# Performance work log

Hardware: AMD Instinct MI355X
Metric: run time of the kernel (lower is better)

## Reference

```python
"""One inference step of a 2-layer hybrid streaming encoder trunk (chunk-causal, CHUNK=64).

Layer 0: short gated convolution mixer (LFM2 style) + SwiGLU FFN.
Layer 1: chunked band attention with clipped relative-position bias (U2 style) + SwiGLU FFN.
Every sub-layer is sandwich-normalised: x = x + RMSNorm_post(f(RMSNorm_pre(x))).

Inputs:
  x_prompt  (BATCH, SEQ, D_MODEL)        first SEQ frames of BATCH new streams (positions 0..SEQ-1)
  x_sample  (DEC_BATCH, DEC_SEQ, D_MODEL) next DEC_SEQ frames of DEC_BATCH running streams (positions PAST_LEN..)
  state_conv (N_CONV_LAYERS, DEC_BATCH, CONV_WIDTH-1, D_MODEL)  last 2 conv-input rows per stream
  cache_k, cache_v (N_ATTN_LAYERS, DEC_BATCH, min(BAND_PAST, PAST_LEN), N_HEADS, HEAD_DIM)
      K/V rows of the newest frames the chunk band can still read
  followed by all weights.

Output tuple:
  y_prompt            (BATCH, SEQ, D_MODEL)
  y_sample            (DEC_BATCH, DEC_SEQ, D_MODEL)
  new_state_conv_p    (N_CONV_LAYERS, BATCH, CONV_WIDTH-1, D_MODEL)   last 2 conv-input rows of the prompt
  new_state_conv_s    (N_CONV_LAYERS, DEC_BATCH, CONV_WIDTH-1, D_MODEL) updated conv buffer of the sample group
  new_cache_k_p, new_cache_v_p (N_ATTN_LAYERS, BATCH, min(BAND_PAST, SEQ), N_HEADS, HEAD_DIM)
  new_cache_k_s, new_cache_v_s (N_ATTN_LAYERS, DEC_BATCH, DEC_SEQ, N_HEADS, HEAD_DIM)  new K/V rows
"""
import jax, jax.numpy as jnp
from jax import lax

D_MODEL = 1024
BATCH = 32
SEQ = 2048
DEPTH = 2
DEC_BATCH = 32
DEC_SEQ = 32
PAST_LEN = 1024

CHUNK = 64
N_MIXERS = 2
N_CONV_LAYERS = (DEPTH + 1) // 2
N_ATTN_LAYERS = DEPTH // 2
CONV_WIDTH = 3
N_HEADS = 16
HEAD_DIM = D_MODEL // N_HEADS
PAST_CHUNKS = 8
BAND_PAST = PAST_CHUNKS * CHUNK
BAND = BAND_PAST + CHUNK
MAX_REL_DIST = 128
D_FF = ((8 * D_MODEL + 3 * 256 - 1) // (3 * 256)) * 256
NORM_EPS = 1e-6
NEG_INF = -1e30


def rmsnorm(x, g):
    xf = x.astype(jnp.float32)
    inv = lax.rsqrt(jnp.mean(xf * xf, axis=-1, keepdims=True) + NORM_EPS)
    return (xf * inv * g.astype(jnp.float32)).astype(x.dtype)


def swiglu_ffn(h, w_gate_up, w_down):
    g, u = jnp.split(h @ w_gate_up, 2, axis=-1)
    return (jax.nn.silu(g) * u) @ w_down


def short_conv_mixer(h, conv_buf, w_in, conv_w, w_out):
    b_gate, c_gate, xh = jnp.split(h @ w_in, 3, axis=-1)
    u = c_gate * xh
    u_ext = jnp.concatenate([conv_buf, u], axis=1)
    T = u.shape[1]
    y = conv_w[0] * u_ext[:, 0:T]
    for tap in range(1, CONV_WIDTH):
        y = y + conv_w[tap] * u_ext[:, tap:tap + T]
    out = (b_gate * y) @ w_out
    return out, u_ext[:, -(CONV_WIDTH - 1):]


def _qkv(h, w_qkv):
    B, T, _ = h.shape
    q, k, v = jnp.split(h @ w_qkv, 3, axis=-1)
    shp = (B, T, N_HEADS, HEAD_DIM)
    return q.reshape(shp), k.reshape(shp), v.reshape(shp)


def _rel_bias(table, q_pos, k_pos):
    rel = jnp.clip(q_pos[:, None] - k_pos[None, :], -MAX_REL_DIST, MAX_REL_DIST) + MAX_REL_DIST
    return table[:, rel].astype(jnp.float32)


def _attend(q, k, v, bias, valid):
    s = jnp.einsum('bqhd,bkhd->bhqk', q, k).astype(jnp.float32) * (HEAD_DIM ** -0.5) + bias
    s = jnp.where(valid, s, NEG_INF)
    p = jax.nn.softmax(s, axis=-1)
    return jnp.einsum('bhqk,bkhd->bqhd', p.astype(v.dtype), v)


def chunk_attention_prompt(h, w_qkv, w_o, table):
    B, S, _ = h.shape
    nc = S // CHUNK
    q, k, v = _qkv(h, w_qkv)
    q_chunks = q.reshape(B, nc, CHUNK, N_HEADS, HEAD_DIM)
    pad = ((0, 0), (BAND_PAST, 0), (0, 0), (0, 0))
    k_pad = jnp.pad(k, pad)
    v_pad = jnp.pad(v, pad)
    band_pos = jnp.arange(BAND)
    bias = _rel_bias(table, jnp.arange(CHUNK) + BAND_PAST, band_pos)

    def one_chunk(c):
        q_c = lax.dynamic_index_in_dim(q_chunks, c, axis=1, keepdims=False)
        k_c = lax.dynamic_slice_in_dim(k_pad, c * CHUNK, BAND, axis=1)
        v_c = lax.dynamic_slice_in_dim(v_pad, c * CHUNK, BAND, axis=1)
        valid = (c * CHUNK - BAND_PAST + band_pos) >= 0
        return _attend(q_c, k_c, v_c, bias, valid)

    o = lax.map(one_chunk, jnp.arange(nc))
    o = jnp.moveaxis(o, 0, 1).reshape(B, S, D_MODEL)
    rows = min(BAND_PAST, S)
    return o @ w_o, k[:, S - rows:], v[:, S - rows:]


def chunk_attention_sample(h, cache_k, cache_v, w_qkv, w_o, table):
    B, T, _ = h.shape
    R = cache_k.shape[1]
    q, k, v = _qkv(h, w_qkv)
    k_all = jnp.concatenate([cache_k, k], axis=1)
    v_all = jnp.concatenate([cache_v, v], axis=1)
    bias = _rel_bias(table, R + jnp.arange(T), jnp.arange(R + T))
    o = _attend(q, k_all, v_all, bias, True).reshape(B, T, D_MODEL)
    return o @ w_o, k, v


def setup_inputs(seed: int = 0) -> dict:
    key = jax.random.key(seed)
    ks = jax.random.split(key, 20)
    f32 = jnp.float32

    def nrm(k, shape, scale):
        return jax.random.normal(k, shape, f32) * scale

    kv_rows = min(BAND_PAST, PAST_LEN)
    d_inv = D_MODEL ** -0.5
    return {
        'x_prompt': nrm(ks[0], (BATCH, SEQ, D_MODEL), 1.0),
        'x_sample': nrm(ks[1], (DEC_BATCH, DEC_SEQ, D_MODEL), 1.0),
        'state_conv': nrm(ks[2], (N_CONV_LAYERS, DEC_BATCH, CONV_WIDTH - 1, D_MODEL), 1.0),
        'cache_k': nrm(ks[3], (N_ATTN_LAYERS, DEC_BATCH, kv_rows, N_HEADS, HEAD_DIM), 1.0),
        'cache_v': nrm(ks[4], (N_ATTN_LAYERS, DEC_BATCH, kv_rows, N_HEADS, HEAD_DIM), 1.0),
        'conv_w_in': nrm(ks[5], (N_CONV_LAYERS, D_MODEL, 3 * D_MODEL), d_inv),
        'conv_kernel': nrm(ks[6], (N_CONV_LAYERS, CONV_WIDTH, D_MODEL), CONV_WIDTH ** -0.5),
        'conv_w_out': nrm(ks[7], (N_CONV_LAYERS, D_MODEL, D_MODEL), d_inv),
        'attn_w_qkv': nrm(ks[8], (N_ATTN_LAYERS, D_MODEL, 3 * D_MODEL), d_inv),
        'attn_w_o': nrm(ks[9], (N_ATTN_LAYERS, D_MODEL, D_MODEL), d_inv),
        'attn_rel_bias': nrm(ks[10], (N_ATTN_LAYERS, N_HEADS, 2 * MAX_REL_DIST + 1), 0.5),
        'norm_mix_pre': 1.0 + nrm(ks[11], (DEPTH, D_MODEL), 0.05),
        'norm_mix_post': 1.0 + nrm(ks[12], (DEPTH, D_MODEL), 0.05),
        'norm_ffn_pre': 1.0 + nrm(ks[13], (DEPTH, D_MODEL), 0.05),
        'norm_ffn_post': 1.0 + nrm(ks[14], (DEPTH, D_MODEL), 0.05),
        'ffn_w_gate_up': nrm(ks[15], (DEPTH, D_MODEL, 2 * D_FF), d_inv),
        'ffn_w_down': nrm(ks[16], (DEPTH, D_FF, D_MODEL), D_FF ** -0.5),
    }


def reference(x_prompt, x_sample, state_conv, cache_k, cache_v, conv_w_in, conv_kernel, conv_w_out,
              attn_w_qkv, attn_w_o, attn_rel_bias, norm_mix_pre, norm_mix_post, norm_ffn_pre,
              norm_ffn_post, ffn_w_gate_up, ffn_w_down):
    xp, xs = x_prompt, x_sample
    conv_p, conv_s, kp_l, vp_l, ks_l, vs_l = [], [], [], [], [], []
    for i in range(DEPTH):
        j = i // N_MIXERS
        hp = rmsnorm(xp, norm_mix_pre[i])
        hs = rmsnorm(xs, norm_mix_pre[i])
        if i % N_MIXERS == 0:
            zero_buf = jnp.zeros((xp.shape[0], CONV_WIDTH - 1, D_MODEL), xp.dtype)
            mp, bp = short_conv_mixer(hp, zero_buf, conv_w_in[j], conv_kernel[j], conv_w_out[j])
            ms, bs = short_conv_mixer(hs, state_conv[j], conv_w_in[j], conv_kernel[j], conv_w_out[j])
            conv_p.append(bp)
            conv_s.append(bs)
        else:
            mp, kp, vp = chunk_attention_prompt(hp, attn_w_qkv[j], attn_w_o[j], attn_rel_bias[j])
            ms, kn, vn = chunk_attention_sample(hs, cache_k[j], cache_v[j], attn_w_qkv[j], attn_w_o[j],
                                                attn_rel_bias[j])
            kp_l.append(kp)
            vp_l.append(vp)
            ks_l.append(kn)
            vs_l.append(vn)
        xp = xp + rmsnorm(mp, norm_mix_post[i])
        xs = xs + rmsnorm(ms, norm_mix_post[i])
        fp = swiglu_ffn(rmsnorm(xp, norm_ffn_pre[i]), ffn_w_gate_up[i], ffn_w_down[i])
        fs = swiglu_ffn(rmsnorm(xs, norm_ffn_pre[i]), ffn_w_gate_up[i], ffn_w_down[i])
        xp = xp + rmsnorm(fp, norm_ffn_post[i])
        xs = xs + rmsnorm(fs, norm_ffn_post[i])
    return (xp, xs, jnp.stack(conv_p), jnp.stack(conv_s), jnp.stack(kp_l), jnp.stack(vp_l),
            jnp.stack(ks_l), jnp.stack(vs_l))
```

## Files before the change

### kernel.hip

```cpp
#include <hip/hip_runtime.h>
#include <hip/hip_cooperative_groups.h>
#include <cstdio>
#include <cstdint>
namespace cg = cooperative_groups;
namespace pg8 {
#define PG8_LAS __attribute__((address_space(3)))
typedef unsigned short bf16_t;
typedef short bf16x8 __attribute__((ext_vector_type(8)));
typedef float f32x4 __attribute__((ext_vector_type(4)));
typedef unsigned u32x4 __attribute__((ext_vector_type(4)));
constexpr int BM = 256, BK = 64, HALF = 128, HTB = HALF * BK * 2  , STAGE_BYTES = 8 * HTB, NXCD = 8, WGM = 8;

__host__ __device__ __forceinline__ int lds_byte(int r, int c) { const int st = (r >> 4) * 2 + (c >> 5), rr = r & 15, cc = c & 31, ob = rr * 64 + cc * 2; return st * 1024 + (ob ^ (((ob >> 9) & 1) << 5)); }
__host__ __device__ __forceinline__ void stage_rc(int b, int& R, int& C) { const int st = b / 1024, sb = b % 1024, swz = sb ^ (((sb >> 9) & 1) << 5); R = (st >> 1) * 16 + swz / 64; C = (st & 1) * 32 + (swz % 64) / 2; }
__host__ __device__ __forceinline__ int perm32(int rho) { const int n = rho >> 4, i = rho & 15; return 8 * (i >> 2) + 4 * n + (i & 3); }

struct Unit { int pm, pn; int kb; };
struct Gemm { const bf16_t* A; const bf16_t* Bt; int M, N, K; int ld; };

struct StaticOrder {
    int nM, nN, nwg, G, c;
    __host__ __device__ void init(int M, int N, int G_, int c_) { nM = M / BM; nN = N / BM; nwg = nM * nN; G = G_; c = c_; }
    __host__ __device__ bool next(int i, Unit& u) const {
        const long L = (long)i * G + c; if (L >= nwg) return false;
        int wgid = (int)L; { const int q = nwg / NXCD, r = nwg % NXCD, xcd = wgid % NXCD, off = wgid / NXCD; wgid = (xcd < r ? xcd * (q + 1) : r * (q + 1) + (xcd - r) * q) + off; }
        const int nig = WGM * nN, gid = wgid / nig, fm = gid * WGM, gsz = (nM - fm) < WGM ? (nM - fm) : WGM;
        u.pm = fm + ((wgid % nig) % gsz); u.pn = (wgid % nig) / gsz; u.kb = 0; return true;
    }
    __device__ __forceinline__ void a_ready(const Unit&) const {}
    __device__ __forceinline__ void done(const Unit&) const {}
};

__device__ __forceinline__ unsigned cvt_pk_bf16(float lo, float hi) { unsigned r; asm volatile("v_cvt_pk_bf16_f32 %0, %1, %2" : "=v"(r) : "v"(lo), "v"(hi)); return r; }
typedef float f32x2 __attribute__((ext_vector_type(2)));
__device__ __forceinline__ f32x2 gelu_pk(f32x2 v) {
    const f32x2 av = __builtin_elementwise_abs(v), d = av * 0.2316418882f + 1.0f;
    f32x2 t; t.x = __builtin_amdgcn_rcpf(d.x); t.y = __builtin_amdgcn_rcpf(d.y);
    f32x2 q = t * 0.5307027145f + (-0.7265760135f); q = q * t + 0.7107068705f; q = q * t + (-0.142248368f); q = q * t + 0.127414796f; q = q * t;
    const f32x2 s = (v * v) * (-0.72134752044f);
    f32x2 e; e.x = __builtin_amdgcn_exp2f(s.x); e.y = __builtin_amdgcn_exp2f(s.y);
    const f32x2 m = v * (q * e), r = v - m;
    f32x2 o; o.x = v.x < 0.f ? m.x : r.x; o.y = v.y < 0.f ? m.y : r.y; return o;
}

template <int ACT  > struct EpiBf16 {
    static constexpr bool PERM = true, AFTER_DRAIN = false; static_assert(ACT == 0 || ACT == 1, "EpiBf16: ACT is 0 (none) or 1 (gelu_pk)");
    bf16_t* O; int ldc; const float* bias; int split_cols; size_t split_stride; float scale0;
    __device__ __forceinline__ void operator()(const f32x4 (&acc)[2][2][4][2], const Unit& u, int wr, int wc, int fr, int fq) const {
        const int row0 = u.pm * BM + wr * 64 + fr; int colt = u.pn * BM; bf16_t* base = O;
        float sc = 1.f; if (split_cols) { const int t = colt / split_cols; base += (size_t)t * split_stride; colt -= t * split_cols; if (t == 0) sc = scale0; }
        const int col0 = colt + wc * 32 + 8 * fq, bcol0 = u.pn * BM + wc * 32 + 8 * fq;
        f32x4 bv[2][2];
#pragma unroll
        for (int bj = 0; bj < 2; ++bj)
#pragma unroll
            for (int n = 0; n < 2; ++n) bv[bj][n] = bias ? *(const f32x4*)(bias + bcol0 + bj * HALF + 4 * n) : (f32x4){0.f, 0.f, 0.f, 0.f};
#pragma unroll
        for (int ai = 0; ai < 2; ++ai)
#pragma unroll
            for (int m = 0; m < 4; ++m) { bf16_t* rowp = base + (size_t)(row0 + ai * HALF + m * 16) * ldc + col0;
#pragma unroll
                for (int bj = 0; bj < 2; ++bj) { f32x4 v0 = acc[ai][bj][m][0] + bv[bj][0], v1 = acc[ai][bj][m][1] + bv[bj][1];
                    if (ACT == 1) { f32x2 a = gelu_pk((f32x2){v0[0], v0[1]}), b = gelu_pk((f32x2){v0[2], v0[3]}), c = gelu_pk((f32x2){v1[0], v1[1]}), d = gelu_pk((f32x2){v1[2], v1[3]});
                        v0 = (f32x4){a.x, a.y, b.x, b.y}; v1 = (f32x4){c.x, c.y, d.x, d.y}; }
                    v0 = v0 * sc; v1 = v1 * sc; u32x4 w; w.x = cvt_pk_bf16(v0[0], v0[1]); w.y = cvt_pk_bf16(v0[2], v0[3]); w.z = cvt_pk_bf16(v1[0], v1[1]); w.w = cvt_pk_bf16(v1[2], v1[3]);
                    *(u32x4*)(rowp + bj * HALF) = w; } }
    }
};
template <class Epi, class Sched, bool ALIGN_EPI = false, bool SP2 = false>
__device__ __forceinline__ void gemm_phase(PG8_LAS unsigned char* lds, const Gemm g, const Sched& S, const Epi& E) {
    int tid_ = threadIdx.x; asm volatile("" : "+v"(tid_)); const int tid = tid_, wid = __builtin_amdgcn_readfirstlane(tid >> 6), lane = tid & 63, wr = wid >> 2, wc = wid & 3, fr = lane & 15, fq = lane >> 4;
    const int K = g.ld, nt = g.K / BK;
    unsigned voffA[2], voffB[2];
#pragma unroll
    for (int i = 0; i < 2; ++i) { int R, C; stage_rc(tid * 16 + i * 8192, R, C); const int Rb = Epi::PERM ? ((R & ~31) + perm32(R & 31)) : R;
        voffA[i] = (unsigned)(R * K + C) * 2u; voffB[i] = (unsigned)(Rb * K + C) * 2u; }
    const size_t kstep = (size_t)(BK * 2);
    const size_t hstep = (size_t)HALF * K * 2;
    const size_t tstep = 2 * hstep;
    const unsigned ldsw = (unsigned)wid * 1024u;
    const int aoff = lds_byte(wr * 64 + fr, fq * 8), boff = lds_byte(wc * 32 + fr, fq * 8);
#define PG8_SA(b, h) (((b) * 2 + (h)) * HTB)
#define PG8_SB(b, h) ((4 + (b) * 2 + (h)) * HTB)
#define PG8_STAGE(bufoff, gbase, voff) do { _Pragma("unroll") for (int _i = 0; _i < 2; ++_i) \
        __builtin_amdgcn_global_load_lds((const unsigned*)((const char*)(gbase) + (voff)[_i]), (PG8_LAS unsigned*)(lds + (bufoff) + ldsw + _i * 8192), 16, 0, 0); } while (0)
#define PG8_LDA(dst, b, h) do { _Pragma("unroll") for (int m = 0; m < 4; ++m) _Pragma("unroll") for (int k = 0; k < 2; ++k) dst[m][k] = *(const PG8_LAS bf16x8*)(lds + PG8_SA(b, h) + aoff + m * 2048 + k * 1024); } while (0)
#define PG8_LDB(dst, b, h) do { _Pragma("unroll") for (int n = 0; n < 2; ++n) _Pragma("unroll") for (int k = 0; k < 2; ++k) dst[n][k] = *(const PG8_LAS bf16x8*)(lds + PG8_SB(b, h) + boff + n * 2048 + k * 1024); } while (0)
#define PG8_MMA(ai, bj, At, Bt) do { __builtin_amdgcn_s_setprio(1); _Pragma("unroll") for (int m = 0; m < 4; ++m) _Pragma("unroll") for (int n = 0; n < 2; ++n) _Pragma("unroll") for (int k = 0; k < 2; ++k) \
        acc[ai][bj][m][n] = __builtin_amdgcn_mfma_f32_16x16x32_bf16(Bt[n][k], At[m][k], acc[ai][bj][m][n], 0, 0, 0); __builtin_amdgcn_s_setprio(0); } while (0)
#define PG8_WAIT_V(n) asm volatile("s_waitcnt vmcnt(" #n ")" ::: "memory")
#define PG8_WAIT_L(n) asm volatile("s_waitcnt lgkmcnt(" #n ")" ::: "memory")
#define PG8_BAR __builtin_amdgcn_s_barrier()
#define PG8_SCHED __builtin_amdgcn_sched_barrier(0)
    Unit cur, nxt; int ui = 0;
    if (!S.next(0, cur)) return;
    f32x4 acc[2][2][4][2];
#pragma unroll
    for (int a = 0; a < 2; ++a)
#pragma unroll
        for (int b = 0; b < 2; ++b)
#pragma unroll
            for (int m = 0; m < 4; ++m)
#pragma unroll
                for (int n = 0; n < 2; ++n) acc[a][b][m][n] = (f32x4){0.f, 0.f, 0.f, 0.f};
    bf16x8 At[4][2], B0[2][2], B1[2][2];
    const char* cA = (const char*)g.A + (size_t)cur.pm * tstep + cur.kb; const char* cB = (const char*)g.Bt + (size_t)cur.pn * tstep + cur.kb;
    S.a_ready(cur);
    if constexpr (SP2) {
        PG8_STAGE(PG8_SB(0, 0), cB, voffB); PG8_STAGE(PG8_SB(0, 1), cB + hstep, voffB); PG8_STAGE(PG8_SA(0, 0), cA, voffA); PG8_STAGE(PG8_SA(0, 1), cA + hstep, voffA);
        if (wr == 1) PG8_BAR;
        PG8_WAIT_V(2); PG8_BAR;
        PG8_STAGE(PG8_SB(1, 0), cB + kstep, voffB); PG8_STAGE(PG8_SA(1, 0), cA + kstep, voffA); PG8_STAGE(PG8_SB(1, 1), cB + hstep + kstep, voffB);
        PG8_WAIT_V(6); PG8_BAR;
    } else {
        PG8_STAGE(PG8_SB(0, 0), cB, voffB); PG8_STAGE(PG8_SA(0, 0), cA, voffA); PG8_STAGE(PG8_SB(0, 1), cB + hstep, voffB); PG8_STAGE(PG8_SA(0, 1), cA + hstep, voffA);
        if (wr == 1) PG8_BAR;
        PG8_WAIT_V(4); PG8_BAR;
        PG8_STAGE(PG8_SB(1, 0), cB + kstep, voffB); PG8_STAGE(PG8_SA(1, 0), cA + kstep, voffA); PG8_STAGE(PG8_SB(1, 1), cB + hstep + kstep, voffB);
        PG8_WAIT_V(6); PG8_BAR;
    }
    for (;;) {
        const bool has_next = S.next(ui + 1, nxt);
        const char* nA = has_next ? (const char*)g.A + (size_t)nxt.pm * tstep + nxt.kb : cA; const char* nB = has_next ? (const char*)g.Bt + (size_t)nxt.pn * tstep + nxt.kb : cB;
        for (int t = 0; t < nt; t += 2) {
            const bool last = (t == nt - 2);
            const char* a1 = cA + (size_t)(t + 1) * kstep;
            const char* a2 = last ? nA : cA + (size_t)(t + 2) * kstep; const char* b2 = last ? nB : cB + (size_t)(t + 2) * kstep;
            const char* a3 = a2 + kstep; const char* b3 = b2 + kstep;
            if (last && has_next) S.a_ready(nxt);
            if constexpr (SP2) {
            PG8_LDB(B0, 0, 0); PG8_LDB(B1, 0, 1); PG8_SCHED; PG8_LDA(At, 0, 0); PG8_STAGE(PG8_SA(1, 1), a1 + hstep, voffA);
            PG8_WAIT_V(8); PG8_WAIT_L(0); PG8_BAR; PG8_MMA(0, 0, At, B0); PG8_MMA(0, 1, At, B1); PG8_BAR; PG8_SCHED;
            PG8_LDA(At, 0, 1); PG8_STAGE(PG8_SB(0, 0), b2, voffB); PG8_STAGE(PG8_SB(0, 1), b2 + hstep, voffB); PG8_STAGE(PG8_SA(0, 0), a2, voffA);
            PG8_WAIT_V(8); PG8_WAIT_L(0); PG8_BAR; PG8_MMA(1, 0, At, B0); PG8_MMA(1, 1, At, B1); PG8_BAR; PG8_SCHED;
            PG8_LDB(B0, 1, 0); PG8_LDB(B1, 1, 1); PG8_SCHED; PG8_LDA(At, 1, 0); PG8_STAGE(PG8_SA(0, 1), a2 + hstep, voffA);
            PG8_WAIT_V(8); PG8_WAIT_L(0); PG8_BAR; PG8_MMA(0, 0, At, B0); PG8_MMA(0, 1, At, B1); PG8_BAR; PG8_SCHED;
            PG8_LDA(At, 1, 1); PG8_STAGE(PG8_SB(1, 0), b3, voffB); PG8_STAGE(PG8_SB(1, 1), b3 + hstep, voffB); PG8_STAGE(PG8_SA(1, 0), a3, voffA);
            PG8_WAIT_V(8); PG8_WAIT_L(0); PG8_BAR; PG8_MMA(1, 0, At, B0); PG8_MMA(1, 1, At, B1); PG8_BAR; PG8_SCHED;
            } else {
            PG8_LDB(B0, 0, 0); PG8_SCHED; PG8_LDA(At, 0, 0); PG8_STAGE(PG8_SA(1, 1), a1 + hstep, voffA);
            PG8_WAIT_L(8); PG8_BAR; PG8_WAIT_L(0); PG8_MMA(0, 0, At, B0); PG8_BAR; PG8_SCHED;
            PG8_LDB(B1, 0, 1); PG8_STAGE(PG8_SB(0, 0), b2, voffB);
            PG8_BAR; PG8_WAIT_L(0); PG8_MMA(0, 1, At, B1); PG8_BAR;
            PG8_LDA(At, 0, 1); PG8_STAGE(PG8_SA(0, 0), a2, voffA);
            PG8_BAR; PG8_WAIT_L(0); PG8_MMA(1, 0, At, B0); PG8_BAR; PG8_SCHED;
            PG8_STAGE(PG8_SB(0, 1), b2 + hstep, voffB);
            PG8_WAIT_V(6); PG8_BAR; PG8_MMA(1, 1, At, B1); PG8_BAR;
            PG8_LDB(B0, 1, 0); PG8_SCHED; PG8_LDA(At, 1, 0); PG8_STAGE(PG8_SA(0, 1), a2 + hstep, voffA);
            PG8_WAIT_L(8); PG8_BAR; PG8_WAIT_L(0); PG8_MMA(0, 0, At, B0); PG8_BAR; PG8_SCHED;
            PG8_LDB(B1, 1, 1); PG8_STAGE(PG8_SB(1, 0), b3, voffB);
            PG8_BAR; PG8_WAIT_L(0); PG8_MMA(0, 1, At, B1); PG8_BAR;
            PG8_LDA(At, 1, 1); PG8_STAGE(PG8_SA(1, 0), a3, voffA);
            PG8_BAR; PG8_WAIT_L(0); PG8_MMA(1, 0, At, B0); PG8_BAR; PG8_SCHED;
            PG8_STAGE(PG8_SB(1, 1), b3 + hstep, voffB);
            PG8_WAIT_V(6); PG8_BAR; PG8_MMA(1, 1, At, B1); PG8_BAR;
            }
        }
        if constexpr (ALIGN_EPI) { if (wr == 0) PG8_BAR; }
        if constexpr (!Epi::AFTER_DRAIN) { E(acc, cur, wr, wc, fr, fq); S.done(cur); }
        if (!has_next) break;
#pragma unroll
        for (int a = 0; a < 2; ++a)
#pragma unroll
            for (int b = 0; b < 2; ++b)
#pragma unroll
                for (int m = 0; m < 4; ++m)
#pragma unroll
                    for (int n = 0; n < 2; ++n) acc[a][b][m][n] = (f32x4){0.f, 0.f, 0.f, 0.f};
        cur = nxt; cA = nA; cB = nB; ++ui;
        if constexpr (ALIGN_EPI) { if (wr == 1) PG8_BAR; }
    }
    PG8_WAIT_V(0);
    if constexpr (!ALIGN_EPI) { if (wr == 0) PG8_BAR; }
    PG8_BAR;
    if constexpr (Epi::AFTER_DRAIN) { E.fused(acc, cur, wr, wc, fr, fq, lds, wid, lane); S.done(cur); }
#undef PG8_SA
#undef PG8_SB
#undef PG8_STAGE
#undef PG8_LDA
#undef PG8_LDB
#undef PG8_MMA
#undef PG8_WAIT_V
#undef PG8_WAIT_L
#undef PG8_BAR
#undef PG8_SCHED
}
}

#define LAS __attribute__((address_space(3)))
typedef unsigned short bf16_t;
typedef unsigned u32x4 __attribute__((ext_vector_type(4)));
typedef unsigned u32x2 __attribute__((ext_vector_type(2)));
typedef float f32x4 __attribute__((ext_vector_type(4)));
typedef float f32x16 __attribute__((ext_vector_type(16)));
typedef short bf16x8 __attribute__((ext_vector_type(8)));
typedef short s16x4 __attribute__((ext_vector_type(4)));

constexpr int D = 1024, NB = 32, SEQ = 2048, DB = 32, DS = 32, NH = 16, HD = 64, DFF = 2816;
constexpr int MP = NB * SEQ;
constexpr int MS = DB * DS;
constexpr int M = MP + MS;
constexpr int CROWS = 512;
constexpr float EPS = 1e-6f;
constexpr float LOG2E = 1.4426950408889634f;
constexpr float QSCALE = 0.125f * LOG2E;
constexpr int NWAVES = 8;
#ifndef REP_KVOUT
#define REP_KVOUT 1
#endif
#ifndef REP_SAMPLE
#define REP_SAMPLE 1
#endif
#ifndef REP_PROMPT
#define REP_PROMPT 1
#endif

constexpr size_t O_Y = 0;
constexpr size_t O_CONVP = (size_t)M * D;
constexpr size_t O_CONVS = O_CONVP + 65536;
constexpr size_t O_KP = O_CONVS + 65536;
constexpr size_t O_VP = O_KP + (size_t)NB * CROWS * D;
constexpr size_t O_KS = O_VP + (size_t)NB * CROWS * D;
constexpr size_t O_VS = O_KS + (size_t)MS * D;
constexpr size_t O_END = O_VS + (size_t)MS * D;

constexpr size_t MiB = 1u << 20;
constexpr size_t WS_WIN = 0, WS_WOUT = 6 * MiB, WS_WGU0 = 8 * MiB, WS_WGU1 = 19 * MiB, WS_WD0 = 30 * MiB, WS_WD1 = 30 * MiB + 5632 * 1024,
                 WS_WQKV = 41 * MiB, WS_WO = 47 * MiB, WS_PART = 50 * MiB  , WS_CTL = 120 * MiB;
constexpr size_t WS_XN = 128 * MiB, WS_A = 258 * MiB, WS_B = 388 * MiB, WS_C = 518 * MiB, WS_MO = 648 * MiB, WS_O = 128 * MiB  , WS_XR = 778 * MiB, WS_END = 908 * MiB;

constexpr int LDS_BYTES = 131072 + 8192, MISC_OFF = 131072 + 4096, CW_BAR = 4096  , CTL_BYTES = 65536;

__device__ __forceinline__ float bf2f(unsigned short b) { return __uint_as_float(((unsigned)b) << 16); }
__device__ __forceinline__ float bflo(unsigned w) { return __uint_as_float(w << 16); }
__device__ __forceinline__ float bfhi(unsigned w) { return __uint_as_float(w & 0xffff0000u); }
__device__ __forceinline__ unsigned pk2(float lo, float hi) { return pg8::cvt_pk_bf16(lo, hi); }
__device__ __forceinline__ float wave_sum(float v) {
#pragma unroll
    for (int o = 1; o < 64; o <<= 1) v += __shfl_xor(v, o);
    return v;
}

namespace pg8 {
struct EpiConvIn {
    static constexpr bool PERM = true, AFTER_DRAIN = false;
    bf16_t* Bg; bf16_t* U;
    __device__ __forceinline__ void operator()(const f32x4 (&acc)[2][2][4][2], const Unit& u, int wr, int wc, int fr, int fq) const {
        const int row0 = u.pm * BM + wr * 64 + fr;
        if (u.pn < 4) {
            const int col0 = u.pn * BM + wc * 32 + 8 * fq;
#pragma unroll
            for (int ai = 0; ai < 2; ++ai)
#pragma unroll
                for (int m = 0; m < 4; ++m) { bf16_t* rowp = Bg + (size_t)(row0 + ai * HALF + m * 16) * 1024 + col0;
#pragma unroll
                    for (int bj = 0; bj < 2; ++bj) { const f32x4 v0 = acc[ai][bj][m][0], v1 = acc[ai][bj][m][1];
                        u32x4 w; w.x = cvt_pk_bf16(v0[0], v0[1]); w.y = cvt_pk_bf16(v0[2], v0[3]); w.z = cvt_pk_bf16(v1[0], v1[1]); w.w = cvt_pk_bf16(v1[2], v1[3]);
                        *(u32x4*)(rowp + bj * HALF) = w; } }
        } else {
            const int col0 = (u.pn - 4) * HALF + wc * 32 + 8 * fq;
#pragma unroll
            for (int ai = 0; ai < 2; ++ai)
#pragma unroll
                for (int m = 0; m < 4; ++m) { bf16_t* rowp = U + (size_t)(row0 + ai * HALF + m * 16) * 1024 + col0;
                    const f32x4 v0 = acc[ai][0][m][0] * acc[ai][1][m][0], v1 = acc[ai][0][m][1] * acc[ai][1][m][1];
                    u32x4 w; w.x = cvt_pk_bf16(v0[0], v0[1]); w.y = cvt_pk_bf16(v0[2], v0[3]); w.z = cvt_pk_bf16(v1[0], v1[1]); w.w = cvt_pk_bf16(v1[2], v1[3]);
                    *(u32x4*)(rowp) = w; }
        }
    }
};
struct EpiSwiGLU {
    static constexpr bool PERM = true, AFTER_DRAIN = false;
    bf16_t* H;
    __device__ __forceinline__ float act(float g, float uu) const { return g * uu * __builtin_amdgcn_rcpf(1.0f + __builtin_amdgcn_exp2f(-1.4426950408889634f * g)); }
    __device__ __forceinline__ void operator()(const f32x4 (&acc)[2][2][4][2], const Unit& u, int wr, int wc, int fr, int fq) const {
        const int row0 = u.pm * BM + wr * 64 + fr;
        const int col0 = u.pn * HALF + wc * 32 + 8 * fq;
#pragma unroll
        for (int ai = 0; ai < 2; ++ai)
#pragma unroll
            for (int m = 0; m < 4; ++m) { bf16_t* rowp = H + (size_t)(row0 + ai * HALF + m * 16) * 2816 + col0;
                const f32x4 g0 = acc[ai][0][m][0], g1 = acc[ai][0][m][1], u0 = acc[ai][1][m][0], u1 = acc[ai][1][m][1];
                u32x4 w; w.x = cvt_pk_bf16(act(g0[0], u0[0]), act(g0[1], u0[1])); w.y = cvt_pk_bf16(act(g0[2], u0[2]), act(g0[3], u0[3]));
                w.z = cvt_pk_bf16(act(g1[0], u1[0]), act(g1[1], u1[1])); w.w = cvt_pk_bf16(act(g1[2], u1[2]), act(g1[3], u1[3]));
                *(u32x4*)(rowp) = w; }
    }
};
struct TailOrder {
    int nsplit, ksub_bytes, G, c;
    __device__ __forceinline__ bool next(int i, Unit& u) const { const int L = i * G + c; if (L >= 16 * nsplit) return false; const int ks = L >> 4, t = L & 15; u.pm = 256 + (t & 3); u.pn = t >> 2; u.kb = ks * ksub_bytes; return true; }
    __device__ __forceinline__ void a_ready(const Unit&) const {}
    __device__ __forceinline__ void done(const Unit&) const {}
};
struct EpiPartF32 {
    static constexpr bool PERM = false, AFTER_DRAIN = false;
    float* P; int ksub_bytes;
    __device__ __forceinline__ void operator()(const f32x4 (&acc)[2][2][4][2], const Unit& u, int wr, int wc, int fr, int fq) const {
        const int ks = u.kb / ksub_bytes; const int row0 = (u.pm - 256) * BM + wr * 64 + fr, col0 = u.pn * BM + wc * 32 + 4 * fq;
        float* base = P + (size_t)ks * 1024 * 1024;
#pragma unroll
        for (int ai = 0; ai < 2; ++ai)
#pragma unroll
            for (int m = 0; m < 4; ++m) { float* rowp = base + (size_t)(row0 + ai * HALF + m * 16) * 1024 + col0;
#pragma unroll
                for (int bj = 0; bj < 2; ++bj)
#pragma unroll
                    for (int n = 0; n < 2; ++n) *(f32x4*)(rowp + bj * HALF + n * 16) = acc[ai][bj][m][n]; }
    }
};
}

struct Args {
    const float *x_prompt, *x_sample, *state_conv, *cache_k, *cache_v, *conv_w_in, *conv_kernel, *conv_w_out, *attn_w_qkv, *attn_w_o, *attn_rel_bias,
        *norm_mix_pre, *norm_mix_post, *norm_ffn_pre, *norm_ffn_post, *ffn_w_gate_up, *ffn_w_down;
    float* out; unsigned char* ws;
};

template <int MODE> __device__ __forceinline__ int dest_row(int n) {
    if (MODE == 1) { const int hh = n / DFF, rem = n - hh * DFF; return ((rem >> 7) << 8) + (hh << 7) + (rem & 127); }
    if (MODE == 2) { if (n < 1024) return n; const int np = n - 1024, hh = np >> 10, rem = np & 1023; return 1024 + ((rem >> 7) << 8) + (hh << 7) + (rem & 127); }
    return n;
}
template <int MODE> __device__ __forceinline__ void transpose_item(const float* W, int K, int N, bf16_t* WT, LAS float* scr, int item, int lane) {
    const int nblk = N / 32, kb = item / nblk, nb = item % nblk, k0 = 64 * kb, n0 = 32 * nb;
#pragma unroll 8
    for (int i = 0; i < 32; ++i) { const int kk = 2 * i + (lane >> 5); scr[kk * 33 + (lane & 31)] = W[(size_t)(k0 + kk) * N + n0 + (lane & 31)]; }
    asm volatile("s_waitcnt lgkmcnt(0)" ::: "memory");
    const int c = lane & 7; const int drow = dest_row<MODE>(n0);
#pragma unroll
    for (int j = 0; j < 4; ++j) { const int n = (lane >> 3) + 8 * j; const LAS float* s = scr + (8 * c) * 33 + n;
        u32x4 o; o.x = pk2(s[0 * 33], s[1 * 33]); o.y = pk2(s[2 * 33], s[3 * 33]); o.z = pk2(s[4 * 33], s[5 * 33]); o.w = pk2(s[6 * 33], s[7 * 33]);
        *(u32x4*)(WT + (size_t)(drow + n) * K + k0 + 8 * c) = o; }
    asm volatile("s_waitcnt lgkmcnt(0)" ::: "memory");
}

__device__ __forceinline__ void norm_row(const float* xrow, const float* g, bf16_t* orow, int lane) {
    const f32x4* xr = (const f32x4*)xrow + lane; const f32x4* gr = (const f32x4*)g + lane;
    f32x4 v[4]; float s = 0.f;
#pragma unroll
    for (int j = 0; j < 4; ++j) { v[j] = xr[64 * j]; s += (v[j].x * v[j].x + v[j].y * v[j].y) + (v[j].z * v[j].z + v[j].w * v[j].w); }
    const float inv = 1.0f / sqrtf(wave_sum(s) * (1.f / D) + EPS);
    u32x2* o8 = (u32x2*)orow + lane;
#pragma unroll
    for (int j = 0; j < 4; ++j) { const f32x4 gg = gr[64 * j]; u32x2 w; w.x = pk2(v[j].x * inv * gg.x, v[j].y * inv * gg.y); w.y = pk2(v[j].z * inv * gg.z, v[j].w * inv * gg.w); o8[64 * j] = w; }
}
template <int XIN> struct ResRaw { u32x2 m[2][4]; f32x4 xf[2][4]; u32x2 xb[2][4]; };
template <int XIN> __device__ __forceinline__ void res_load(ResRaw<XIN>& R, const Args& a, const bf16_t* MO, const bf16_t* XR, const float* part, int nsplit, int m0, int NGW, int lane) {
#pragma unroll
    for (int k = 0; k < 2; ++k) {
        const int m = (k == 0) ? m0 : ((m0 + NGW < M) ? m0 + NGW : m0);
        if (m >= MP) {
            const f32x4* pp = (const f32x4*)(part + (size_t)(m - MP) * D) + lane;
#pragma unroll
            for (int j = 0; j < 4; ++j) { f32x4 sacc = pp[64 * j];
                for (int ks = 1; ks < nsplit; ++ks) sacc = sacc + pp[(size_t)ks * 262144 + 64 * j];
                u32x2 w; w.x = pk2(sacc.x, sacc.y); w.y = pk2(sacc.z, sacc.w); R.m[k][j] = w; }
        } else {
            const u32x2* mr = (const u32x2*)(MO + (size_t)m * D) + lane;
#pragma unroll
            for (int j = 0; j < 4; ++j) R.m[k][j] = mr[64 * j];
        }
        if (XIN == 0) { const float* xr = m < MP ? a.x_prompt + (size_t)m * D : a.x_sample + (size_t)(m - MP) * D;
#pragma unroll
            for (int j = 0; j < 4; ++j) R.xf[k][j] = ((const f32x4*)xr + lane)[64 * j];
        } else { const u32x2* xr = (const u32x2*)(XR + (size_t)m * D) + lane;
#pragma unroll
            for (int j = 0; j < 4; ++j) R.xb[k][j] = xr[64 * j]; }
    }
}
template <int XIN, int XOUT> __device__ __forceinline__ void res_pass(const Args& a, const bf16_t* MO, bf16_t* XR, bf16_t* XN, float* Y, const float* gp, const float* gn, const float* part, int nsplit, int gw, int NGW, int lane) {
    const f32x4* gr = (const f32x4*)gp + lane;
    ResRaw<XIN> nx;
    if (gw < M) res_load<XIN>(nx, a, MO, XR, part, nsplit, gw, NGW, lane);
    for (int m0 = gw; m0 < M; m0 += 2 * NGW) {
        int mm[2]; mm[0] = m0; mm[1] = (m0 + NGW < M) ? m0 + NGW : m0;
        const ResRaw<XIN> cur = nx;
        if (m0 + 2 * NGW < M) res_load<XIN>(nx, a, MO, XR, part, nsplit, m0 + 2 * NGW, NGW, lane);
        f32x4 mv[2][4], xv[2][4]; float s[2] = {0.f, 0.f};
#pragma unroll
        for (int k = 0; k < 2; ++k)
#pragma unroll
            for (int j = 0; j < 4; ++j) { const u32x2 w = cur.m[k][j]; mv[k][j] = (f32x4){bflo(w.x), bfhi(w.x), bflo(w.y), bfhi(w.y)};
                if (XIN == 0) xv[k][j] = cur.xf[k][j]; else { const u32x2 x = cur.xb[k][j]; xv[k][j] = (f32x4){bflo(x.x), bfhi(x.x), bflo(x.y), bfhi(x.y)}; }
                s[k] += (mv[k][j].x * mv[k][j].x + mv[k][j].y * mv[k][j].y) + (mv[k][j].z * mv[k][j].z + mv[k][j].w * mv[k][j].w); }
        float inv[2], s2[2] = {0.f, 0.f};
#pragma unroll
        for (int k = 0; k < 2; ++k) inv[k] = 1.0f / sqrtf(wave_sum(s[k]) * (1.f / D) + EPS);
#pragma unroll
        for (int k = 0; k < 2; ++k)
#pragma unroll
            for (int j = 0; j < 4; ++j) { const f32x4 gg = gr[64 * j]; xv[k][j] = xv[k][j] + mv[k][j] * inv[k] * gg;
                s2[k] += (xv[k][j].x * xv[k][j].x + xv[k][j].y * xv[k][j].y) + (xv[k][j].z * xv[k][j].z + xv[k][j].w * xv[k][j].w); }
        if (XOUT == 1) {
#pragma unroll
            for (int k = 0; k < 2; ++k) { f32x4* xo = (f32x4*)(Y + (size_t)mm[k] * D) + lane;
#pragma unroll
                for (int j = 0; j < 4; ++j) xo[64 * j] = xv[k][j]; }
        } else {
            const f32x4* g2 = (const f32x4*)gn + lane;
#pragma unroll
            for (int k = 0; k < 2; ++k) {
                const float inv2 = 1.0f / sqrtf(wave_sum(s2[k]) * (1.f / D) + EPS);
                u32x2* xo = (u32x2*)(XR + (size_t)mm[k] * D) + lane; u32x2* o8 = (u32x2*)(XN + (size_t)mm[k] * D) + lane;
#pragma unroll
                for (int j = 0; j < 4; ++j) { const f32x4 gg = g2[64 * j]; const f32x4 x = xv[k][j];
                    u32x2 wx; wx.x = pk2(x.x, x.y); wx.y = pk2(x.z, x.w); xo[64 * j] = wx;
                    u32x2 w; w.x = pk2(x.x * inv2 * gg.x, x.y * inv2 * gg.y); w.y = pk2(x.z * inv2 * gg.z, x.w * inv2 * gg.w); o8[64 * j] = w; }
            }
        }
    }
}

namespace att {
__device__ __forceinline__ int crow(int i, int h) { return (i & 3) + 8 * (i >> 2) + 4 * h; }
typedef short v4i16_t __attribute__((ext_vector_type(4)));
__device__ __forceinline__ s16x4 vtr(const LAS unsigned char* p) { return __builtin_bit_cast(s16x4, __builtin_amdgcn_ds_read_tr16_b64_v4i16((LAS v4i16_t*)p)); }
struct Item { const bf16_t* q; const bf16_t* kc; const bf16_t* vc; const bf16_t* kn; const bf16_t* vn; bf16_t* o; float* kso; float* vso; const float* kcf; const float* vcf; int nc, kt0, kt1, qpos0, head; };

__device__ __forceinline__ void load_tile(const Item& it, int kt, int lane, bf16x8 (&kf)[4], u32x4 (&vr)[4]) {
    const int r = lane & 31, h = lane >> 5;
    if (it.kcf && kt < it.nc) {
        const float* kp = it.kcf + (size_t)kt * 32 * 1024 + (size_t)r * 1024 + 8 * h; const float* vp = it.vcf + (size_t)kt * 32 * 1024 + (size_t)(lane >> 3) * 1024 + (lane & 7) * 8;
#pragma unroll
        for (int s = 0; s < 4; ++s) { const f32x4 a = *(const f32x4*)(kp + 16 * s), b = *(const f32x4*)(kp + 16 * s + 4);
            u32x4 w; w.x = pk2(a.x, a.y); w.y = pk2(a.z, a.w); w.z = pk2(b.x, b.y); w.w = pk2(b.z, b.w); kf[s] = __builtin_bit_cast(bf16x8, w); }
#pragma unroll
        for (int i = 0; i < 4; ++i) { const f32x4 a = *(const f32x4*)(vp + (size_t)8 * i * 1024), b = *(const f32x4*)(vp + (size_t)8 * i * 1024 + 4);
            u32x4 w; w.x = pk2(a.x, a.y); w.y = pk2(a.z, a.w); w.z = pk2(b.x, b.y); w.w = pk2(b.z, b.w); vr[i] = w; }
        return;
    }
    const bf16_t* kp = it.kn + (size_t)(kt - it.nc) * 32 * 1024;
    const bf16_t* vp = it.vn + (size_t)(kt - it.nc) * 32 * 1024;
#pragma unroll
    for (int s = 0; s < 4; ++s) kf[s] = *(const bf16x8*)(kp + (size_t)r * 1024 + 16 * s + 8 * h);
#pragma unroll
    for (int i = 0; i < 4; ++i) vr[i] = *(const u32x4*)(vp + (size_t)((lane >> 3) + 8 * i) * 1024 + (lane & 7) * 8);
}

__device__ __forceinline__ void attn_item(const Item& it, LAS unsigned char* vlds, LAS float* tab, const float* table, int lane) {
    const int r = lane & 31, h = lane >> 5;
    asm volatile("s_waitcnt lgkmcnt(0)" ::: "memory");
    for (int i = lane; i < 257; i += 64) tab[i] = table[it.head * 257 + i] * LOG2E;
    bf16x8 qf[4];
#pragma unroll
    for (int s = 0; s < 4; ++s) qf[s] = *(const bf16x8*)(it.q + (size_t)r * 1024 + 16 * s + 8 * h);
    f32x16 o0, o1;
#pragma unroll
    for (int i = 0; i < 16; ++i) { o0[i] = 0.f; o1[i] = 0.f; }
    float mrun = -1e30f, lrun = 0.f;
    asm volatile("s_waitcnt lgkmcnt(0)" ::: "memory");
    const float cfar = tab[256];
    const int qpos = it.qpos0 + r;
    const int i16 = lane & 15, q4 = i16 >> 2, p4 = i16 & 3, g = (lane >> 4) & 1;
    const LAS unsigned char* trbase = vlds + (4 * h + q4) * 128 + (16 * g + 4 * p4) * 2;
    bf16x8 kf[4]; u32x4 vr[4];
    load_tile(it, it.kt0, lane, kf, vr);
    for (int kt = it.kt0; kt < it.kt1; ++kt) {
        bf16x8 kn_[4]; u32x4 vn_[4];
        if (kt + 1 < it.kt1) load_tile(it, kt + 1, lane, kn_, vn_);
        else {
#pragma unroll
            for (int s = 0; s < 4; ++s) { kn_[s] = kf[s]; vn_[s] = vr[s]; }
        }
        asm volatile("s_waitcnt lgkmcnt(0)" ::: "memory");
#pragma unroll
        for (int i = 0; i < 4; ++i) *(LAS u32x4*)(vlds + ((lane >> 3) + 8 * i) * 128 + (lane & 7) * 16) = vr[i];
        f32x16 p;
#pragma unroll
        for (int i = 0; i < 16; ++i) p[i] = 0.f;
#pragma unroll
        for (int s = 0; s < 4; ++s) p = __builtin_amdgcn_mfma_f32_32x32x16_bf16(kf[s], qf[s], p, 0, 0, 0);
        const int kb = 32 * kt;
        if (it.qpos0 - (kb + 31) >= 128) {
#pragma unroll
            for (int i = 0; i < 16; ++i) p[i] += cfar;
        } else {
#pragma unroll
            for (int i = 0; i < 16; ++i) { int dd = qpos - (kb + crow(i, h)); dd = dd < -128 ? -128 : (dd > 128 ? 128 : dd); p[i] += tab[dd + 128]; }
        }
        float tm = p[0];
#pragma unroll
        for (int i = 1; i < 16; ++i) tm = fmaxf(tm, p[i]);
        tm = fmaxf(tm, __shfl_xor(tm, 32));
        const float mnew = fmaxf(mrun, tm);
        const float sc = __builtin_amdgcn_exp2f(mrun - mnew);
        mrun = mnew;
        float ps = 0.f;
#pragma unroll
        for (int i = 0; i < 16; ++i) { p[i] = __builtin_amdgcn_exp2f(p[i] - mnew); ps += p[i]; }
        lrun = lrun * sc + ps;
#pragma unroll
        for (int i = 0; i < 16; ++i) { o0[i] *= sc; o1[i] *= sc; }
        u32x4 w0, w1;
        w0.x = pk2(p[0], p[1]); w0.y = pk2(p[2], p[3]); w0.z = pk2(p[4], p[5]); w0.w = pk2(p[6], p[7]);
        w1.x = pk2(p[8], p[9]); w1.y = pk2(p[10], p[11]); w1.z = pk2(p[12], p[13]); w1.w = pk2(p[14], p[15]);
        const bf16x8 pf0 = __builtin_bit_cast(bf16x8, w0), pf1 = __builtin_bit_cast(bf16x8, w1);
        asm volatile("s_waitcnt lgkmcnt(0)" ::: "memory");
#pragma unroll
        for (int s = 0; s < 2; ++s) {
            const s16x4 a_lo = vtr(trbase + (16 * s) * 128), a_hi = vtr(trbase + (16 * s + 8) * 128);
            const s16x4 b_lo = vtr(trbase + (16 * s) * 128 + 64), b_hi = vtr(trbase + (16 * s + 8) * 128 + 64);
            const bf16x8 va = __builtin_shufflevector(a_lo, a_hi, 0, 1, 2, 3, 4, 5, 6, 7), vb = __builtin_shufflevector(b_lo, b_hi, 0, 1, 2, 3, 4, 5, 6, 7);
            o0 = __builtin_amdgcn_mfma_f32_32x32x16_bf16(va, s == 0 ? pf0 : pf1, o0, 0, 0, 0);
            o1 = __builtin_amdgcn_mfma_f32_32x32x16_bf16(vb, s == 0 ? pf0 : pf1, o1, 0, 0, 0);
        }
#pragma unroll
        for (int s = 0; s < 4; ++s) { kf[s] = kn_[s]; vr[s] = vn_[s]; }
    }
    if (it.kso) {
        load_tile(it, it.nc, lane, kf, vr);
#pragma unroll
        for (int s = 0; s < 4; ++s) { const u32x4 w = __builtin_bit_cast(u32x4, kf[s]); float* d = it.kso + (size_t)r * 1024 + 16 * s + 8 * h;
            *(f32x4*)d = (f32x4){bflo(w.x), bfhi(w.x), bflo(w.y), bfhi(w.y)}; *(f32x4*)(d + 4) = (f32x4){bflo(w.z), bfhi(w.z), bflo(w.w), bfhi(w.w)}; }
#pragma unroll
        for (int i = 0; i < 4; ++i) { const u32x4 w = vr[i]; float* d = it.vso + (size_t)((lane >> 3) + 8 * i) * 1024 + (lane & 7) * 8;
            *(f32x4*)d = (f32x4){bflo(w.x), bfhi(w.x), bflo(w.y), bfhi(w.y)}; *(f32x4*)(d + 4) = (f32x4){bflo(w.z), bfhi(w.z), bflo(w.w), bfhi(w.w)}; }
    }
    lrun += __shfl_xor(lrun, 32);
    const float inv = 1.0f / lrun;
    bf16_t* orow = it.o + (size_t)r * 1024 + 4 * h;
#pragma unroll
    for (int g4 = 0; g4 < 4; ++g4) {
        u32x2 a, b;
        a.x = pk2(o0[4 * g4] * inv, o0[4 * g4 + 1] * inv); a.y = pk2(o0[4 * g4 + 2] * inv, o0[4 * g4 + 3] * inv);
        b.x = pk2(o1[4 * g4] * inv, o1[4 * g4 + 1] * inv); b.y = pk2(o1[4 * g4 + 2] * inv, o1[4 * g4 + 3] * inv);
        *(u32x2*)(orow + 8 * g4) = a; *(u32x2*)(orow + 32 + 8 * g4) = b;
    }
}

constexpr int KROW = 144, KTILE = 64 * KROW, VTILE = 64 * 128, A_K = 0, A_V = 2 * KTILE, A_TAB = A_V + 2 * VTILE, A_SLOT = A_TAB + 1296;
__device__ __forceinline__ float max3f(float a, float b, float c) { float r; asm("v_max3_f32 %0, %1, %2, %3" : "=v"(r) : "v"(a), "v"(b), "v"(c)); return r; }
__device__ __forceinline__ void attn_unit(int b, int hh, int cq, const bf16_t* Qg, const bf16_t* Kg, const bf16_t* Vg, bf16_t* Og, float* kout, float* vout, const float* table, LAS unsigned char* lds, int tid, int lane, int wave) {
    constexpr float THR = 8.0f;
    const int r = lane & 31, h = lane >> 5;
    const int c = 4 * cq + (wave >> 1), half = wave & 1;
    const int j0 = (4 * cq - 8) > 0 ? (4 * cq - 8) : 0, j1 = 4 * cq + 3;
    const size_t rb = (size_t)b * SEQ;
    LAS float* tab = (LAS float*)(lds + A_TAB);
    if (tid < 324) tab[tid] = table[hh * 257 + (tid < 256 ? tid : 256)] * LOG2E;
    const int lrow = tid >> 3, lch = tid & 7;
    const bf16_t* kgp = Kg + (rb + lrow) * D + hh * HD + lch * 8; const bf16_t* vgp = Vg + (rb + lrow) * D + hh * HD + lch * 8;
    const int kwoff = A_K + lrow * KROW + lch * 16, vwoff = A_V + lrow * 128 + ((lch ^ (((lrow >> 1) & 1) << 2)) << 4);
    const long korow = (long)b * CROWS - (SEQ - CROWS) + lrow; float* kop = kout + korow * D + hh * HD + lch * 8; float* vop = vout + korow * D + hh * HD + lch * 8;
#define ATT_KVOUT(tile) do { if (cq >= 6 && (tile) >= 4 * cq) { float* kd = kop + (long)(tile) * 64 * D; float* vd = vop + (long)(tile) * 64 * D; \
        *(f32x4*)kd = (f32x4){bflo(kreg.x), bfhi(kreg.x), bflo(kreg.y), bfhi(kreg.y)}; *(f32x4*)(kd + 4) = (f32x4){bflo(kreg.z), bfhi(kreg.z), bflo(kreg.w), bfhi(kreg.w)}; \
        *(f32x4*)vd = (f32x4){bflo(vreg.x), bfhi(vreg.x), bflo(vreg.y), bfhi(vreg.y)}; *(f32x4*)(vd + 4) = (f32x4){bflo(vreg.z), bfhi(vreg.z), bflo(vreg.w), bfhi(vreg.w)}; } } while (0)
    u32x4 kreg = *(const u32x4*)(kgp + (size_t)j0 * 64 * D), vreg = *(const u32x4*)(vgp + (size_t)j0 * 64 * D);
    bf16x8 qf[4];
    const bf16_t* qp = Qg + (rb + 64 * c + 32 * half + r) * D + hh * HD + 8 * h;
#pragma unroll
    for (int s = 0; s < 4; ++s) qf[s] = *(const bf16x8*)(qp + 16 * s);
    *(LAS u32x4*)(lds + kwoff) = kreg; *(LAS u32x4*)(lds + vwoff) = vreg;
    ATT_KVOUT(j0);
    kreg = *(const u32x4*)(kgp + (size_t)(j0 + 1) * 64 * D); vreg = *(const u32x4*)(vgp + (size_t)(j0 + 1) * 64 * D);
    f32x16 o0, o1;
#pragma unroll
    for (int i = 0; i < 16; ++i) { o0[i] = 0.f; o1[i] = 0.f; }
    float mrun = 0.f, lrun = 0.f;
    const int i16 = lane & 15, q4 = i16 >> 2, p4 = i16 & 3, g = (lane >> 4) & 1;
    const int troff = A_V + (4 * h + q4) * 128 + ((32 * g) ^ (((q4 >> 1) & 1) << 6)) + 8 * p4;
    const int kroff = A_K + r * KROW + 16 * h;
    __syncthreads();
    const float cfar = tab[256];
    f32x16 negf;
#pragma unroll
    for (int i = 0; i < 16; ++i) negf[i] = cfar;
    asm volatile("" : "+v"(negf));
    const int qpos = 64 * c + 32 * half + r;
    bool first = true;
    for (int j = j0; j <= j1; ++j) {
        const int bufk = ((j - j0) & 1) * KTILE, bufv = ((j - j0) & 1) * VTILE;
        if (j < j1) { const int nbk = ((j + 1 - j0) & 1) * KTILE, nbv = ((j + 1 - j0) & 1) * VTILE; *(LAS u32x4*)(lds + nbk + kwoff) = kreg; *(LAS u32x4*)(lds + nbv + vwoff) = vreg; ATT_KVOUT(j + 1); }
        if (j + 2 <= j1) { kreg = *(const u32x4*)(kgp + (size_t)(j + 2) * 64 * D); vreg = *(const u32x4*)(vgp + (size_t)(j + 2) * 64 * D); }
        if (j >= c - 8 && j <= c) {
            f32x16 p0, p1;
            bf16x8 ka[4], kb[4];
#pragma unroll
            for (int s = 0; s < 4; ++s) { ka[s] = *(const LAS bf16x8*)(lds + bufk + kroff + 32 * s); kb[s] = *(const LAS bf16x8*)(lds + bufk + kroff + 32 * KROW + 32 * s); }
            if (j <= c - 3) {
                p0 = __builtin_amdgcn_mfma_f32_32x32x16_bf16(ka[0], qf[0], negf, 0, 0, 0);
                p1 = __builtin_amdgcn_mfma_f32_32x32x16_bf16(kb[0], qf[0], negf, 0, 0, 0);
            } else {
                const LAS float* tb = tab + (qpos - 64 * j - 4 * h + 128 - 59);
#pragma unroll
                for (int i = 0; i < 16; ++i) { p0[i] = tb[59 - ((i & 3) + 8 * (i >> 2))] - mrun; p1[i] = tb[59 - 32 - ((i & 3) + 8 * (i >> 2))] - mrun; }
                p0 = __builtin_amdgcn_mfma_f32_32x32x16_bf16(ka[0], qf[0], p0, 0, 0, 0);
                p1 = __builtin_amdgcn_mfma_f32_32x32x16_bf16(kb[0], qf[0], p1, 0, 0, 0);
            }
#pragma unroll
            for (int s = 1; s < 4; ++s) {
                p0 = __builtin_amdgcn_mfma_f32_32x32x16_bf16(ka[s], qf[s], p0, 0, 0, 0);
                p1 = __builtin_amdgcn_mfma_f32_32x32x16_bf16(kb[s], qf[s], p1, 0, 0, 0);
            }
            float ta = max3f(p0[0], p0[1], p1[0]), tb2 = max3f(p0[2], p0[3], p1[1]);
            ta = max3f(ta, p1[2], p1[3]);
#pragma unroll
            for (int i = 4; i < 16; i += 4) { ta = max3f(ta, p0[i], p0[i + 1]); tb2 = max3f(tb2, p0[i + 2], p0[i + 3]); ta = max3f(ta, p1[i], p1[i + 1]); tb2 = max3f(tb2, p1[i + 2], p1[i + 3]); }
            float tm = fmaxf(ta, tb2);
            { auto rr = __builtin_amdgcn_permlane32_swap(__float_as_uint(tm), __float_as_uint(tm), false, false); tm = fmaxf(__uint_as_float(rr[0]), __uint_as_float(rr[1])); }
            if (first || __any(tm > THR)) {
                const float dl = first ? tm : fmaxf(tm, 0.f); mrun += dl;
                const float sc = __builtin_amdgcn_exp2f(-dl); lrun *= sc;
#pragma unroll
                for (int i = 0; i < 16; ++i) { p0[i] -= dl; p1[i] -= dl; o0[i] *= sc; o1[i] *= sc; negf[i] = cfar - mrun; }
                asm volatile("" : "+v"(negf));
                first = false;
            }
            float ps0 = 0.f, ps1 = 0.f;
#pragma unroll
            for (int i = 0; i < 16; ++i) { p0[i] = __builtin_amdgcn_exp2f(p0[i]); p1[i] = __builtin_amdgcn_exp2f(p1[i]); ps0 += p0[i]; ps1 += p1[i]; }
            lrun += ps0 + ps1;
            u32x4 w0, w1, w2, w3;
            w0.x = pk2(p0[0], p0[1]); w0.y = pk2(p0[2], p0[3]); w0.z = pk2(p0[4], p0[5]); w0.w = pk2(p0[6], p0[7]);
            w1.x = pk2(p0[8], p0[9]); w1.y = pk2(p0[10], p0[11]); w1.z = pk2(p0[12], p0[13]); w1.w = pk2(p0[14], p0[15]);
            w2.x = pk2(p1[0], p1[1]); w2.y = pk2(p1[2], p1[3]); w2.z = pk2(p1[4], p1[5]); w2.w = pk2(p1[6], p1[7]);
            w3.x = pk2(p1[8], p1[9]); w3.y = pk2(p1[10], p1[11]); w3.z = pk2(p1[12], p1[13]); w3.w = pk2(p1[14], p1[15]);
            const bf16x8 pf[4] = {__builtin_bit_cast(bf16x8, w0), __builtin_bit_cast(bf16x8, w1), __builtin_bit_cast(bf16x8, w2), __builtin_bit_cast(bf16x8, w3)};
#pragma unroll
            for (int ks = 0; ks < 4; ++ks) {
                const LAS unsigned char* tb = lds + bufv + troff + ks * 16 * 128;
                const s16x4 a_lo = vtr(tb), a_hi = vtr(tb + 8 * 128);
                const LAS unsigned char* tb1 = lds + bufv + (troff ^ 64) + ks * 16 * 128;
                const s16x4 b_lo = vtr(tb1), b_hi = vtr(tb1 + 8 * 128);
                const bf16x8 va = __builtin_shufflevector(a_lo, a_hi, 0, 1, 2, 3, 4, 5, 6, 7), vb = __builtin_shufflevector(b_lo, b_hi, 0, 1, 2, 3, 4, 5, 6, 7);
                o0 = __builtin_amdgcn_mfma_f32_32x32x16_bf16(va, pf[ks], o0, 0, 0, 0);
                o1 = __builtin_amdgcn_mfma_f32_32x32x16_bf16(vb, pf[ks], o1, 0, 0, 0);
            }
        }
        asm volatile("s_waitcnt lgkmcnt(0)\n\ts_barrier" ::: "memory");
    }
    lrun += __shfl_xor(lrun, 32);
    const float inv = 1.0f / lrun;
    bf16_t* orow = Og + (rb + 64 * c + 32 * half + r) * D + hh * HD + 4 * h;
#pragma unroll
    for (int g4 = 0; g4 < 4; ++g4) {
        u32x2 x, y;
        x.x = pk2(o0[4 * g4] * inv, o0[4 * g4 + 1] * inv); x.y = pk2(o0[4 * g4 + 2] * inv, o0[4 * g4 + 3] * inv);
        y.x = pk2(o1[4 * g4] * inv, o1[4 * g4 + 1] * inv); y.y = pk2(o1[4 * g4 + 2] * inv, o1[4 * g4 + 3] * inv);
        *(u32x2*)(orow + 8 * g4) = x; *(u32x2*)(orow + 32 + 8 * g4) = y;
    }
#undef ATT_KVOUT
}
}

#define XB_TMO      128
#define XB_XCNT(j)  (256  + 64 * (j))
#define XB_XSUB(j)  (1280 + 64 * (j))
#define XB_XGEN(j)  (2304 + 64 * (j))
#define XB_TOP      3328
#define XB_TOPGEN   3392
#define XCD_BAR_WORDS 3456
#define XB_SPIN_CAP (1u << 18)

__device__ __forceinline__ unsigned xb_ld(unsigned* p)              { return __hip_atomic_load(p, __ATOMIC_RELAXED, __HIP_MEMORY_SCOPE_AGENT); }
__device__ __forceinline__ unsigned xb_add(unsigned* p, unsigned v) { return __hip_atomic_fetch_add(p, v, __ATOMIC_RELAXED, __HIP_MEMORY_SCOPE_AGENT); }
__device__ __forceinline__ unsigned xb_xcc_id() { return (unsigned)__builtin_amdgcn_s_getreg((3 << 11) | 20) & 0xFu; }
#define XB_SPIN(cond, bar) do { unsigned _sp = 0; while (cond) { __builtin_amdgcn_s_sleep(1); \
    if ((++_sp & 255u) == 0u) { if (xb_ld(&(bar)[XB_TMO])) break; if (_sp > XB_SPIN_CAP) { atomicAdd(&(bar)[XB_TMO], 1u); break; } } } } while (0)

struct XcdBarrier {
    unsigned* bar; unsigned x;
    volatile LAS unsigned* st;
};

__device__ __forceinline__ XcdBarrier xcd_barrier_post(unsigned* bar, volatile LAS unsigned* st) {
    XcdBarrier b; b.bar = bar; b.x = xb_xcc_id(); b.st = st;
    if (threadIdx.x == 0) (void)xb_add(&bar[XB_XCNT(b.x)], 1u);
    return b;
}
__device__ __forceinline__ void xcd_barrier_complete(unsigned* bar, unsigned x, unsigned& nloc, unsigned& nx) {
    const unsigned G = gridDim.x * gridDim.y * gridDim.z;
    unsigned sum, cnt, mine, sp = 0u;
    for (;;) {
        sum = 0u; cnt = 0u; mine = 0u;
#pragma unroll
        for (unsigned j = 0; j < 16; ++j) { const unsigned c = xb_ld(&bar[XB_XCNT(j)]); sum += c; cnt += (c > 0u) ? 1u : 0u; mine = (j == x) ? c : mine; }
        if (sum == G) break;
        __builtin_amdgcn_s_sleep(1);
        if ((++sp & 255u) == 0u) { if (xb_ld(&bar[XB_TMO])) break; if (sp > XB_SPIN_CAP) { atomicAdd(&bar[XB_TMO], 1u); break; } }
    }
    nloc = mine > 0u ? mine : 1u; nx = cnt > 0u ? cnt : 1u;
}

__device__ __forceinline__ void xcd_barrier(const XcdBarrier& b) {
    asm volatile("s_waitcnt vmcnt(0)" ::: "memory");
    __syncthreads();
    if (threadIdx.x == 0) {
        unsigned* bar = b.bar;
        __builtin_amdgcn_s_waitcnt(0);
        unsigned nloc = b.st[0], nx = b.st[1];
        if (nloc == 0u) { xcd_barrier_complete(bar, b.x, nloc, nx); b.st[0] = nloc; b.st[1] = nx; }
        const unsigned old = xb_add(&bar[XB_XSUB(b.x)], 1u);
        const unsigned gen = old / nloc;
        if (old + 1u == (gen + 1u) * nloc) {
            __builtin_amdgcn_fence(__ATOMIC_RELEASE, "agent");
            asm volatile("s_waitcnt vmcnt(0)" ::: "memory");
            const unsigned og = xb_add(&bar[XB_TOP], 1u);
            const unsigned tg = og / nx;
            if (og + 1u == (tg + 1u) * nx) xb_add(&bar[XB_TOPGEN], 1u);
            else XB_SPIN(xb_ld(&bar[XB_TOPGEN]) == tg, bar);
            __builtin_amdgcn_fence(__ATOMIC_ACQUIRE, "agent");
            xb_add(&bar[XB_XGEN(b.x)], 1u);
            asm volatile("s_waitcnt vmcnt(0)" ::: "memory");
        } else {
            XB_SPIN(xb_ld(&bar[XB_XGEN(b.x)]) == gen, bar);
            __builtin_amdgcn_fence(__ATOMIC_ACQUIRE, "agent");
            asm volatile("s_waitcnt vmcnt(0)" ::: "memory");
        }
    }
    __syncthreads();
}


__global__ void __launch_bounds__(NWAVES * 64, 2) fwd_kernel(Args a) {
    extern __shared__ __attribute__((aligned(16))) unsigned char lds_raw[];
    cg::grid_group grid = cg::this_grid();
    LAS unsigned char* lds = (LAS unsigned char*)lds_raw;
    int tid = threadIdx.x, lane = tid & 63; const int wave = __builtin_amdgcn_readfirstlane(tid >> 6);
    const int G = gridDim.x, gw = blockIdx.x * NWAVES + wave, NGW = G * NWAVES;
    unsigned char* ws = a.ws;
    bf16_t *Win_t, *Wout_t, *Wgu_t0, *Wgu_t1, *Wd_t0, *Wd_t1, *Wqkv_t, *Wo_t, *XN, *BA, *BB, *BC, *MO, *OB, *HB, *XR; float *Y, *PART; unsigned* qctr;
#define DERIVE() do { size_t z_ = 0; asm volatile("" : "+s"(z_)); unsigned char* w_ = a.ws + z_;     \
        Win_t = (bf16_t*)(w_ + WS_WIN); Wout_t = (bf16_t*)(w_ + WS_WOUT); Wgu_t0 = (bf16_t*)(w_ + WS_WGU0); Wgu_t1 = (bf16_t*)(w_ + WS_WGU1); \
        Wd_t0 = (bf16_t*)(w_ + WS_WD0); Wd_t1 = (bf16_t*)(w_ + WS_WD1); Wqkv_t = (bf16_t*)(w_ + WS_WQKV); Wo_t = (bf16_t*)(w_ + WS_WO); \
        XN = (bf16_t*)(w_ + WS_XN); BA = (bf16_t*)(w_ + WS_A); BB = (bf16_t*)(w_ + WS_B); BC = (bf16_t*)(w_ + WS_C); MO = (bf16_t*)(w_ + WS_MO); OB = (bf16_t*)(w_ + WS_O); HB = BA; \
        XR = (bf16_t*)(w_ + WS_XR); Y = a.out + O_Y; PART = (float*)(w_ + WS_PART); qctr = (unsigned*)(w_ + WS_CTL); } while (0)
    DERIVE(); tid = threadIdx.x; asm volatile("" : "+v"(tid)); lane = tid & 63;
    { volatile LAS unsigned* st0 = (volatile LAS unsigned*)(lds + MISC_OFF); if (tid < 16) st0[tid] = 0u; }
    __syncthreads();
    XcdBarrier bar = xcd_barrier_post((unsigned*)(ws + WS_CTL) + CW_BAR, (volatile LAS unsigned*)(lds + MISC_OFF) + 8);
    if (a.out == nullptr) grid.sync();

    DERIVE(); tid = threadIdx.x; asm volatile("" : "+v"(tid)); lane = tid & 63;
    {
        LAS float* scr = (LAS float*)(lds + wave * 16384);
        constexpr int I_IN = 16 * 96, I_OUT = 16 * 32, I_GU = 16 * 176, I_D = 44 * 32;
        constexpr int NITEMS = 2 * I_IN + 2 * I_OUT + 2 * I_GU + 2 * I_D;
        for (int it = gw; it < NITEMS; it += NGW) {
            int r = it;
            if (r < I_IN) { transpose_item<2>(a.conv_w_in, D, 3 * D, Win_t, scr, r, lane); continue; } r -= I_IN;
            if (r < I_OUT) { transpose_item<0>(a.conv_w_out, D, D, Wout_t, scr, r, lane); continue; } r -= I_OUT;
            if (r < I_GU) { transpose_item<1>(a.ffn_w_gate_up, D, 2 * DFF, Wgu_t0, scr, r, lane); continue; } r -= I_GU;
            if (r < I_GU) { transpose_item<1>(a.ffn_w_gate_up + (size_t)D * 2 * DFF, D, 2 * DFF, Wgu_t1, scr, r, lane); continue; } r -= I_GU;
            if (r < I_D) { transpose_item<0>(a.ffn_w_down, DFF, D, Wd_t0, scr, r, lane); continue; } r -= I_D;
            if (r < I_D) { transpose_item<0>(a.ffn_w_down + (size_t)DFF * D, DFF, D, Wd_t1, scr, r, lane); continue; } r -= I_D;
            if (r < I_IN) { transpose_item<0>(a.attn_w_qkv, D, 3 * D, Wqkv_t, scr, r, lane); continue; } r -= I_IN;
            transpose_item<0>(a.attn_w_o, D, D, Wo_t, scr, r, lane);
        }
        for (int m = gw; m < M; m += NGW) { const float* xr = m < MP ? a.x_prompt + (size_t)m * D : a.x_sample + (size_t)(m - MP) * D; norm_row(xr, a.norm_mix_pre, XN + (size_t)m * D, lane); }
    }
    xcd_barrier(bar);
    DERIVE(); tid = threadIdx.x; asm volatile("" : "+v"(tid)); lane = tid & 63;
    { pg8::Gemm g{XN, Win_t, M, 3 * D, D, D}; pg8::StaticOrder S; S.init(M, 3 * D, G, (int)blockIdx.x); pg8::EpiConvIn E{BA, BB};
      pg8::gemm_phase<pg8::EpiConvIn, pg8::StaticOrder, true, true>(lds, g, S, E); }
    xcd_barrier(bar);
    DERIVE(); tid = threadIdx.x; asm volatile("" : "+v"(tid)); lane = tid & 63;
    {
        const f32x4* wp = (const f32x4*)a.conv_kernel + lane;
        f32x4 w0[4], w1[4], w2[4];
#pragma unroll
        for (int j = 0; j < 4; ++j) { w0[j] = wp[64 * j]; w1[j] = wp[256 + 64 * j]; w2[j] = wp[512 + 64 * j]; }
        for (int blk = gw; blk < M / 4; blk += NGW) {
            const int m0 = blk * 4; const bool samp = m0 >= MP; const int t0 = samp ? ((m0 - MP) & 31) : (m0 & 2047); const int b = samp ? ((m0 - MP) >> 5) : (m0 >> 11); const int T = samp ? DS : SEQ;
            const u32x2* up = (const u32x2*)(BB + (size_t)m0 * D) + lane; const u32x2* bp = (const u32x2*)(BA + (size_t)m0 * D) + lane;
            u32x2 ur[6][4], br[4][4];
#pragma unroll
            for (int k = 2; k < 6; ++k)
#pragma unroll
                for (int j = 0; j < 4; ++j) { ur[k][j] = up[(k - 2) * 256 + 64 * j]; br[k - 2][j] = bp[(k - 2) * 256 + 64 * j]; }
            f32x4 h0[4], h1[4];
            if (t0 > 0) {
#pragma unroll
                for (int j = 0; j < 4; ++j) { const u32x2 a0 = up[64 * j - 512], a1 = up[64 * j - 256];
                    h0[j] = (f32x4){bflo(a0.x), bfhi(a0.x), bflo(a0.y), bfhi(a0.y)}; h1[j] = (f32x4){bflo(a1.x), bfhi(a1.x), bflo(a1.y), bfhi(a1.y)}; }
            } else if (samp) {
                const f32x4* st = (const f32x4*)(a.state_conv + (size_t)b * 2 * D) + lane;
#pragma unroll
                for (int j = 0; j < 4; ++j) { h0[j] = st[64 * j]; h1[j] = st[256 + 64 * j]; }
            } else {
#pragma unroll
                for (int j = 0; j < 4; ++j) { h0[j] = (f32x4){0.f, 0.f, 0.f, 0.f}; h1[j] = h0[j]; }
            }
            u32x2* yo = (u32x2*)(BC + (size_t)m0 * D) + lane;
            float* so = (t0 == T - 4) ? a.out + (samp ? O_CONVS : O_CONVP) + (size_t)b * 2 * D : nullptr;
#pragma unroll
            for (int j = 0; j < 4; ++j) {
                f32x4 u2 = h0[j], u1 = h1[j];
#pragma unroll
                for (int k = 0; k < 4; ++k) {
                    const u32x2 uw = ur[k + 2][j]; const f32x4 u0 = (f32x4){bflo(uw.x), bfhi(uw.x), bflo(uw.y), bfhi(uw.y)};
                    const u32x2 bw = br[k][j]; const f32x4 bg = (f32x4){bflo(bw.x), bfhi(bw.x), bflo(bw.y), bfhi(bw.y)};
                    const f32x4 y = bg * (w0[j] * u2 + w1[j] * u1 + w2[j] * u0);
                    u32x2 o; o.x = pk2(y.x, y.y); o.y = pk2(y.z, y.w); yo[k * 256 + 64 * j] = o;
                    if (so && k >= 2) *((f32x4*)(so + (size_t)(k - 2) * D) + lane + 64 * j) = u0;
                    u2 = u1; u1 = u0;
                }
            }
        }
    }
    xcd_barrier(bar);
    DERIVE(); tid = threadIdx.x; asm volatile("" : "+v"(tid)); lane = tid & 63;
    { pg8::Gemm g{BC, Wout_t, MP, D, D, D}; pg8::StaticOrder S; S.init(MP, D, G, (int)blockIdx.x); pg8::EpiBf16<0> E{MO, D, nullptr, 0, 0, 1.f};
      pg8::gemm_phase<pg8::EpiBf16<0>, pg8::StaticOrder, true, true>(lds, g, S, E); }
    { constexpr int KS = D / 4; pg8::Gemm g{BC, Wout_t, M, D, KS, D}; pg8::TailOrder S{4, KS * 2, G, (int)blockIdx.x}; pg8::EpiPartF32 E{PART, KS * 2};
      pg8::gemm_phase<pg8::EpiPartF32, pg8::TailOrder, true, true>(lds, g, S, E); }
    xcd_barrier(bar);
    DERIVE(); tid = threadIdx.x; asm volatile("" : "+v"(tid)); lane = tid & 63;
    res_pass<0, 0>(a, MO, XR, XN, Y, a.norm_mix_post, a.norm_ffn_pre, PART, 4, gw, NGW, lane);
    xcd_barrier(bar);
    DERIVE(); tid = threadIdx.x; asm volatile("" : "+v"(tid)); lane = tid & 63;
    { pg8::Gemm g{XN, Wgu_t0, M, 2 * DFF, D, D}; pg8::StaticOrder S; S.init(M, 2 * DFF, G, (int)blockIdx.x); pg8::EpiSwiGLU E{HB};
      pg8::gemm_phase<pg8::EpiSwiGLU, pg8::StaticOrder, true, true>(lds, g, S, E); }
    xcd_barrier(bar);
    DERIVE(); tid = threadIdx.x; asm volatile("" : "+v"(tid)); lane = tid & 63;
    { pg8::Gemm g{HB, Wd_t0, MP, D, DFF, DFF}; pg8::StaticOrder S; S.init(MP, D, G, (int)blockIdx.x); pg8::EpiBf16<0> E{MO, D, nullptr, 0, 0, 1.f};
      pg8::gemm_phase<pg8::EpiBf16<0>, pg8::StaticOrder, true, true>(lds, g, S, E); }
    { constexpr int KS = DFF / 11; pg8::Gemm g{HB, Wd_t0, M, D, KS, DFF}; pg8::TailOrder S{11, KS * 2, G, (int)blockIdx.x}; pg8::EpiPartF32 E{PART, KS * 2};
      pg8::gemm_phase<pg8::EpiPartF32, pg8::TailOrder, true, true>(lds, g, S, E); }
    xcd_barrier(bar);
    DERIVE(); tid = threadIdx.x; asm volatile("" : "+v"(tid)); lane = tid & 63;
    res_pass<1, 0>(a, MO, XR, XN, Y, a.norm_ffn_post, a.norm_mix_pre + D, PART, 11, gw, NGW, lane);
    xcd_barrier(bar);
    DERIVE(); tid = threadIdx.x; asm volatile("" : "+v"(tid)); lane = tid & 63;
    { pg8::Gemm g{XN, Wqkv_t, M, 3 * D, D, D}; pg8::StaticOrder S; S.init(M, 3 * D, G, (int)blockIdx.x);
      pg8::EpiBf16<0> E{BA, D, nullptr, D, (size_t)(WS_B - WS_A) / 2, QSCALE};
      pg8::gemm_phase<pg8::EpiBf16<0>, pg8::StaticOrder, true, true>(lds, g, S, E); }
    xcd_barrier(bar);
    DERIVE(); tid = threadIdx.x; asm volatile("" : "+v"(tid)); lane = tid & 63;
    {
        constexpr int NGS1 = (DB * NH) / 8, NPU1 = NB * NH * 8, NGS = NGS1 * REP_SAMPLE, NPU = NPU1 * REP_PROMPT;
        LAS unsigned char* vlds = lds + wave * 4096; LAS float* tabw = (LAS float*)(lds + 32768 + wave * 1088);
        volatile LAS int* slot = (volatile LAS int*)(lds + 65536);
        if (tid == 0) *slot = (int)atomicAdd(qctr, 1u);
        __syncthreads();
        int wi = *slot;
        __syncthreads();
        while (wi < NGS + NPU) {
            int nxt = 0;
            if (tid == 0) nxt = (int)atomicAdd(qctr, 1u);
            if (wi < NGS) {
                att::Item it;
                const int si = (wi % NGS1) * 8 + wave, b = si >> 4, hh = si & 15;
                const size_t rb = (size_t)MP + (size_t)b * DS;
                it.q = BA + rb * D + hh * HD; it.o = OB + rb * D + hh * HD;
                it.kc = nullptr; it.vc = nullptr; it.kcf = a.cache_k + (size_t)b * CROWS * D + hh * HD; it.vcf = a.cache_v + (size_t)b * CROWS * D + hh * HD; it.kn = BB + rb * D + hh * HD; it.vn = BC + rb * D + hh * HD; it.nc = CROWS / 32;
                it.kt0 = 0; it.kt1 = CROWS / 32 + 1; it.qpos0 = CROWS; it.head = hh;
                it.kso = (wi < NGS1) ? a.out + O_KS + (size_t)b * DS * D + hh * HD : nullptr; it.vso = a.out + O_VS + (size_t)b * DS * D + hh * HD;
                att::attn_item(it, vlds, tabw, a.attn_rel_bias, lane);
            } else {
                const int u = (wi - NGS) % NPU1, bh = u >> 3, cq = 7 - (u & 7);
                att::attn_unit(bh >> 4, bh & 15, cq, BA, BB, BC, OB, a.out + O_KP, a.out + O_VP, a.attn_rel_bias, lds, tid, lane, wave);
            }
            __syncthreads();
            if (tid == 0) *slot = nxt;
            __syncthreads();
            wi = *slot;
        }
    }
    xcd_barrier(bar);
    DERIVE(); tid = threadIdx.x; asm volatile("" : "+v"(tid)); lane = tid & 63;
    { pg8::Gemm g{OB, Wo_t, MP, D, D, D}; pg8::StaticOrder S; S.init(MP, D, G, (int)blockIdx.x); pg8::EpiBf16<0> E{MO, D, nullptr, 0, 0, 1.f};
      pg8::gemm_phase<pg8::EpiBf16<0>, pg8::StaticOrder, true, true>(lds, g, S, E); }
    { constexpr int KS = D / 4; pg8::Gemm g{OB, Wo_t, M, D, KS, D}; pg8::TailOrder S{4, KS * 2, G, (int)blockIdx.x}; pg8::EpiPartF32 E{PART, KS * 2};
      pg8::gemm_phase<pg8::EpiPartF32, pg8::TailOrder, true, true>(lds, g, S, E); }
    xcd_barrier(bar);
    DERIVE(); tid = threadIdx.x; asm volatile("" : "+v"(tid)); lane = tid & 63;
    res_pass<1, 0>(a, MO, XR, XN, Y, a.norm_mix_post + D, a.norm_ffn_pre + D, PART, 4, gw, NGW, lane);
    xcd_barrier(bar);
    DERIVE(); tid = threadIdx.x; asm volatile("" : "+v"(tid)); lane = tid & 63;
    { pg8::Gemm g{XN, Wgu_t1, M, 2 * DFF, D, D}; pg8::StaticOrder S; S.init(M, 2 * DFF, G, (int)blockIdx.x); pg8::EpiSwiGLU E{HB};
      pg8::gemm_phase<pg8::EpiSwiGLU, pg8::StaticOrder, true, true>(lds, g, S, E); }
    xcd_barrier(bar);
    DERIVE(); tid = threadIdx.x; asm volatile("" : "+v"(tid)); lane = tid & 63;
    { pg8::Gemm g{HB, Wd_t1, MP, D, DFF, DFF}; pg8::StaticOrder S; S.init(MP, D, G, (int)blockIdx.x); pg8::EpiBf16<0> E{MO, D, nullptr, 0, 0, 1.f};
      pg8::gemm_phase<pg8::EpiBf16<0>, pg8::StaticOrder, true, true>(lds, g, S, E); }
    { constexpr int KS = DFF / 11; pg8::Gemm g{HB, Wd_t1, M, D, KS, DFF}; pg8::TailOrder S{11, KS * 2, G, (int)blockIdx.x}; pg8::EpiPartF32 E{PART, KS * 2};
      pg8::gemm_phase<pg8::EpiPartF32, pg8::TailOrder, true, true>(lds, g, S, E); }
    xcd_barrier(bar);
    DERIVE(); tid = threadIdx.x; asm volatile("" : "+v"(tid)); lane = tid & 63;
    res_pass<1, 1>(a, MO, XR, XN, Y, a.norm_ffn_post + D, nullptr, PART, 11, gw, NGW, lane);
}

extern "C" void kernel_launch(void* const* d_in, const int* in_sizes, int n_in, void* d_out, int out_size, void* d_ws, size_t ws_size, hipStream_t stream) {
    static int grid = 0;
    if (grid == 0) {
        if (n_in != 17 || (size_t)out_size != O_END || ws_size < WS_END) { fprintf(stderr, "kernel_launch: unexpected shapes n_in %d out %d ws %zu\n", n_in, out_size, ws_size); grid = -1; return; }
        int dev = 0, cus = 0, per_cu = 0;
        hipGetDevice(&dev); hipDeviceGetAttribute(&cus, hipDeviceAttributeMultiprocessorCount, dev);
        if (hipFuncSetAttribute((const void*)fwd_kernel, hipFuncAttributeMaxDynamicSharedMemorySize, LDS_BYTES) != hipSuccess) { fprintf(stderr, "kernel_launch: hipFuncSetAttribute failed\n"); grid = -1; return; }
        if (hipOccupancyMaxActiveBlocksPerMultiprocessor(&per_cu, (const void*)fwd_kernel, NWAVES * 64, LDS_BYTES) != hipSuccess || per_cu < 1) { fprintf(stderr, "kernel_launch: occupancy query says %d\n", per_cu); per_cu = 1; }
        (void)hipGetLastError();
        grid = cus;
    }
    if (grid < 0) return;
    if (hipMemsetAsync((char*)d_ws + WS_CTL, 0, CTL_BYTES, stream) != hipSuccess) { fprintf(stderr, "kernel_launch: memset failed\n"); return; }
    Args a{};
    const float** p = (const float**)&a;
    for (int i = 0; i < 17; ++i) p[i] = (const float*)d_in[i];
    a.out = (float*)d_out; a.ws = (unsigned char*)d_ws;
    void* args[] = {&a};
    hipError_t e = hipLaunchCooperativeKernel((const void*)fwd_kernel, dim3(grid), dim3(NWAVES * 64), args, LDS_BYTES, stream);
    if (e != hipSuccess) fprintf(stderr, "cooperative launch failed: %s (grid %d)\n", hipGetErrorString(e), grid);
}
```

Baseline: 4.145 ms.

## Fold pre-norm gains into weights and apply row inverse-RMS in GEMM epilogues

The pre-RMSNorm gain vectors are multiplied into the transposed weight matrices during the one-time weight prep. The per-row inverse RMS is saved to a small buffer and applied in the epilogues of the in-projection, QKV and gate/up GEMMs (squared for the c*x product). This removes the separate normalized-activation buffer XN: GEMMs read the bf16 residual XR directly, cutting one full-size activation write per norm. Numerics change slightly because the gain is now rounded into bf16 weights and the unnormalized residual is fed to the MFMA.

```diff
diff --git a/kernel.hip b/kernel.hip
--- a/kernel.hip
+++ b/kernel.hip
@@ -45,6 +45,7 @@
 
 template <int ACT  > struct EpiBf16 {
     static constexpr bool PERM = true, AFTER_DRAIN = false; static_assert(ACT == 0 || ACT == 1, "EpiBf16: ACT is 0 (none) or 1 (gelu_pk)");
+    __device__ __forceinline__ void pre(const Unit&, int, int) const {}
     bf16_t* O; int ldc; const float* bias; int split_cols; size_t split_stride; float scale0;
     __device__ __forceinline__ void operator()(const f32x4 (&acc)[2][2][4][2], const Unit& u, int wr, int wc, int fr, int fq) const {
         const int row0 = u.pm * BM + wr * 64 + fr; int colt = u.pn * BM; bf16_t* base = O;
@@ -127,6 +128,7 @@
             const char* a1 = cA + (size_t)(t + 1) * kstep;
             const char* a2 = last ? nA : cA + (size_t)(t + 2) * kstep; const char* b2 = last ? nB : cB + (size_t)(t + 2) * kstep;
             const char* a3 = a2 + kstep; const char* b3 = b2 + kstep;
+            if (last) E.pre(cur, wr, fr);
             if (last && has_next) S.a_ready(nxt);
             if constexpr (SP2) {
             PG8_LDB(B0, 0, 0); PG8_LDB(B1, 0, 1); PG8_SCHED; PG8_LDA(At, 0, 0); PG8_STAGE(PG8_SA(1, 1), a1 + hstep, voffA);
@@ -244,7 +246,10 @@
 namespace pg8 {
 struct EpiConvIn {
     static constexpr bool PERM = true, AFTER_DRAIN = false;
-    bf16_t* Bg; bf16_t* U;
+    bf16_t* Bg; bf16_t* U; const float* inv; mutable float rs[8];
+    __device__ __forceinline__ void pre(const Unit& u, int wr, int fr) const {
+#pragma unroll
+        for (int i = 0; i < 8; ++i) rs[i] = inv[u.pm * BM + (i >> 2) * HALF + wr * 64 + (i & 3) * 16 + fr]; }
     __device__ __forceinline__ void operator()(const f32x4 (&acc)[2][2][4][2], const Unit& u, int wr, int wc, int fr, int fq) const {
         const int row0 = u.pm * BM + wr * 64 + fr;
         if (u.pn < 4) {
@@ -254,7 +259,7 @@
 #pragma unroll
                 for (int m = 0; m < 4; ++m) { bf16_t* rowp = Bg + (size_t)(row0 + ai * HALF + m * 16) * 1024 + col0;
 #pragma unroll
-                    for (int bj = 0; bj < 2; ++bj) { const f32x4 v0 = acc[ai][bj][m][0], v1 = acc[ai][bj][m][1];
+                    for (int bj = 0; bj < 2; ++bj) { const float r1 = rs[ai * 4 + m]; const f32x4 v0 = acc[ai][bj][m][0] * r1, v1 = acc[ai][bj][m][1] * r1;
                         u32x4 w; w.x = cvt_pk_bf16(v0[0], v0[1]); w.y = cvt_pk_bf16(v0[2], v0[3]); w.z = cvt_pk_bf16(v1[0], v1[1]); w.w = cvt_pk_bf16(v1[2], v1[3]);
                         *(u32x4*)(rowp + bj * HALF) = w; } }
         } else {
@@ -263,7 +268,7 @@
             for (int ai = 0; ai < 2; ++ai)
 #pragma unroll
                 for (int m = 0; m < 4; ++m) { bf16_t* rowp = U + (size_t)(row0 + ai * HALF + m * 16) * 1024 + col0;
-                    const f32x4 v0 = acc[ai][0][m][0] * acc[ai][1][m][0], v1 = acc[ai][0][m][1] * acc[ai][1][m][1];
+                    const float r2 = rs[ai * 4 + m] * rs[ai * 4 + m]; const f32x4 v0 = acc[ai][0][m][0] * acc[ai][1][m][0] * r2, v1 = acc[ai][0][m][1] * acc[ai][1][m][1] * r2;
                     u32x4 w; w.x = cvt_pk_bf16(v0[0], v0[1]); w.y = cvt_pk_bf16(v0[2], v0[3]); w.z = cvt_pk_bf16(v1[0], v1[1]); w.w = cvt_pk_bf16(v1[2], v1[3]);
                     *(u32x4*)(rowp) = w; }
         }
@@ -271,7 +276,10 @@
 };
 struct EpiSwiGLU {
     static constexpr bool PERM = true, AFTER_DRAIN = false;
-    bf16_t* H;
+    bf16_t* H; const float* inv; mutable float rs[8];
+    __device__ __forceinline__ void pre(const Unit& u, int wr, int fr) const {
+#pragma unroll
+        for (int i = 0; i < 8; ++i) rs[i] = inv[u.pm * BM + (i >> 2) * HALF + wr * 64 + (i & 3) * 16 + fr]; }
     __device__ __forceinline__ float act(float g, float uu) const { return g * uu * __builtin_amdgcn_rcpf(1.0f + __builtin_amdgcn_exp2f(-1.4426950408889634f * g)); }
     __device__ __forceinline__ void operator()(const f32x4 (&acc)[2][2][4][2], const Unit& u, int wr, int wc, int fr, int fq) const {
         const int row0 = u.pm * BM + wr * 64 + fr;
@@ -280,10 +288,29 @@
         for (int ai = 0; ai < 2; ++ai)
 #pragma unroll
             for (int m = 0; m < 4; ++m) { bf16_t* rowp = H + (size_t)(row0 + ai * HALF + m * 16) * 2816 + col0;
-                const f32x4 g0 = acc[ai][0][m][0], g1 = acc[ai][0][m][1], u0 = acc[ai][1][m][0], u1 = acc[ai][1][m][1];
+                const float r1 = rs[ai * 4 + m]; const f32x4 g0 = acc[ai][0][m][0] * r1, g1 = acc[ai][0][m][1] * r1, u0 = acc[ai][1][m][0] * r1, u1 = acc[ai][1][m][1] * r1;
                 u32x4 w; w.x = cvt_pk_bf16(act(g0[0], u0[0]), act(g0[1], u0[1])); w.y = cvt_pk_bf16(act(g0[2], u0[2]), act(g0[3], u0[3]));
                 w.z = cvt_pk_bf16(act(g1[0], u1[0]), act(g1[1], u1[1])); w.w = cvt_pk_bf16(act(g1[2], u1[2]), act(g1[3], u1[3]));
                 *(u32x4*)(rowp) = w; }
+    }
+};
+struct EpiQKVs {
+    static constexpr bool PERM = true, AFTER_DRAIN = false;
+    bf16_t* O; size_t split_stride; const float* inv; float qscale; mutable float rs[8];
+    __device__ __forceinline__ void pre(const Unit& u, int wr, int fr) const {
+#pragma unroll
+        for (int i = 0; i < 8; ++i) rs[i] = inv[u.pm * BM + (i >> 2) * HALF + wr * 64 + (i & 3) * 16 + fr]; }
+    __device__ __forceinline__ void operator()(const f32x4 (&acc)[2][2][4][2], const Unit& u, int wr, int wc, int fr, int fq) const {
+        const int t = u.pn >> 2; bf16_t* base = O + (size_t)t * split_stride; const float sc = t == 0 ? qscale : 1.f;
+        const int row0 = u.pm * BM + wr * 64 + fr, col0 = (u.pn & 3) * BM + wc * 32 + 8 * fq;
+#pragma unroll
+        for (int ai = 0; ai < 2; ++ai)
+#pragma unroll
+            for (int m = 0; m < 4; ++m) { bf16_t* rowp = base + (size_t)(row0 + ai * HALF + m * 16) * 1024 + col0; const float r1 = rs[ai * 4 + m] * sc;
+#pragma unroll
+                for (int bj = 0; bj < 2; ++bj) { const f32x4 v0 = acc[ai][bj][m][0] * r1, v1 = acc[ai][bj][m][1] * r1;
+                    u32x4 w; w.x = cvt_pk_bf16(v0[0], v0[1]); w.y = cvt_pk_bf16(v0[2], v0[3]); w.z = cvt_pk_bf16(v1[0], v1[1]); w.w = cvt_pk_bf16(v1[2], v1[3]);
+                    *(u32x4*)(rowp + bj * HALF) = w; } }
     }
 };
 struct TailOrder {
@@ -295,6 +322,7 @@
 struct EpiPartF32 {
     static constexpr bool PERM = false, AFTER_DRAIN = false;
     float* P; int ksub_bytes;
+    __device__ __forceinline__ void pre(const Unit&, int, int) const {}
     __device__ __forceinline__ void operator()(const f32x4 (&acc)[2][2][4][2], const Unit& u, int wr, int wc, int fr, int fq) const {
         const int ks = u.kb / ksub_bytes; const int row0 = (u.pm - 256) * BM + wr * 64 + fr, col0 = u.pn * BM + wc * 32 + 4 * fq;
         float* base = P + (size_t)ks * 1024 * 1024;
@@ -321,28 +349,31 @@
     if (MODE == 2) { if (n < 1024) return n; const int np = n - 1024, hh = np >> 10, rem = np & 1023; return 1024 + ((rem >> 7) << 8) + (hh << 7) + (rem & 127); }
     return n;
 }
-template <int MODE> __device__ __forceinline__ void transpose_item(const float* W, int K, int N, bf16_t* WT, LAS float* scr, int item, int lane) {
+template <int MODE> __device__ __forceinline__ void transpose_item(const float* W, int K, int N, bf16_t* WT, LAS float* scr, int item, int lane, const float* gk) {
     const int nblk = N / 32, kb = item / nblk, nb = item % nblk, k0 = 64 * kb, n0 = 32 * nb;
 #pragma unroll 8
     for (int i = 0; i < 32; ++i) { const int kk = 2 * i + (lane >> 5); scr[kk * 33 + (lane & 31)] = W[(size_t)(k0 + kk) * N + n0 + (lane & 31)]; }
     asm volatile("s_waitcnt lgkmcnt(0)" ::: "memory");
     const int c = lane & 7; const int drow = dest_row<MODE>(n0);
+    f32x4 ga = (f32x4){1.f, 1.f, 1.f, 1.f}, gb = ga;
+    if (gk) { ga = *(const f32x4*)(gk + k0 + 8 * c); gb = *(const f32x4*)(gk + k0 + 8 * c + 4); }
 #pragma unroll
     for (int j = 0; j < 4; ++j) { const int n = (lane >> 3) + 8 * j; const LAS float* s = scr + (8 * c) * 33 + n;
-        u32x4 o; o.x = pk2(s[0 * 33], s[1 * 33]); o.y = pk2(s[2 * 33], s[3 * 33]); o.z = pk2(s[4 * 33], s[5 * 33]); o.w = pk2(s[6 * 33], s[7 * 33]);
+        u32x4 o; o.x = pk2(s[0 * 33] * ga.x, s[1 * 33] * ga.y); o.y = pk2(s[2 * 33] * ga.z, s[3 * 33] * ga.w); o.z = pk2(s[4 * 33] * gb.x, s[5 * 33] * gb.y); o.w = pk2(s[6 * 33] * gb.z, s[7 * 33] * gb.w);
         *(u32x4*)(WT + (size_t)(drow + n) * K + k0 + 8 * c) = o; }
     asm volatile("s_waitcnt lgkmcnt(0)" ::: "memory");
 }
 
-__device__ __forceinline__ void norm_row(const float* xrow, const float* g, bf16_t* orow, int lane) {
-    const f32x4* xr = (const f32x4*)xrow + lane; const f32x4* gr = (const f32x4*)g + lane;
+__device__ __forceinline__ void norm_row(const float* xrow, bf16_t* orow, float* invp, int lane) {
+    const f32x4* xr = (const f32x4*)xrow + lane;
     f32x4 v[4]; float s = 0.f;
 #pragma unroll
     for (int j = 0; j < 4; ++j) { v[j] = xr[64 * j]; s += (v[j].x * v[j].x + v[j].y * v[j].y) + (v[j].z * v[j].z + v[j].w * v[j].w); }
+    u32x2* o8 = (u32x2*)orow + lane;
+#pragma unroll
+    for (int j = 0; j < 4; ++j) { u32x2 w; w.x = pk2(v[j].x, v[j].y); w.y = pk2(v[j].z, v[j].w); o8[64 * j] = w; }
     const float inv = 1.0f / sqrtf(wave_sum(s) * (1.f / D) + EPS);
-    u32x2* o8 = (u32x2*)orow + lane;
-#pragma unroll
-    for (int j = 0; j < 4; ++j) { const f32x4 gg = gr[64 * j]; u32x2 w; w.x = pk2(v[j].x * inv * gg.x, v[j].y * inv * gg.y); w.y = pk2(v[j].z * inv * gg.z, v[j].w * inv * gg.w); o8[64 * j] = w; }
+    if (lane == 0) *invp = inv;
 }
 template <int XIN> struct ResRaw { u32x2 m[2][4]; f32x4 xf[2][4]; u32x2 xb[2][4]; };
 template <int XIN> __device__ __forceinline__ void res_load(ResRaw<XIN>& R, const Args& a, const bf16_t* MO, const bf16_t* XR, const float* part, int nsplit, int m0, int NGW, int lane) {
@@ -368,7 +399,7 @@
             for (int j = 0; j < 4; ++j) R.xb[k][j] = xr[64 * j]; }
     }
 }
-template <int XIN, int XOUT> __device__ __forceinline__ void res_pass(const Args& a, const bf16_t* MO, bf16_t* XR, bf16_t* XN, float* Y, const float* gp, const float* gn, const float* part, int nsplit, int gw, int NGW, int lane) {
+template <int XIN, int XOUT> __device__ __forceinline__ void res_pass(const Args& a, const bf16_t* MO, bf16_t* XR, float* INV, float* Y, const float* gp, const float* part, int nsplit, int gw, int NGW, int lane) {
     const f32x4* gr = (const f32x4*)gp + lane;
     ResRaw<XIN> nx;
     if (gw < M) res_load<XIN>(nx, a, MO, XR, part, nsplit, gw, NGW, lane);
@@ -397,15 +428,13 @@
 #pragma unroll
                 for (int j = 0; j < 4; ++j) xo[64 * j] = xv[k][j]; }
         } else {
-            const f32x4* g2 = (const f32x4*)gn + lane;
 #pragma unroll
             for (int k = 0; k < 2; ++k) {
                 const float inv2 = 1.0f / sqrtf(wave_sum(s2[k]) * (1.f / D) + EPS);
-                u32x2* xo = (u32x2*)(XR + (size_t)mm[k] * D) + lane; u32x2* o8 = (u32x2*)(XN + (size_t)mm[k] * D) + lane;
-#pragma unroll
-                for (int j = 0; j < 4; ++j) { const f32x4 gg = g2[64 * j]; const f32x4 x = xv[k][j];
-                    u32x2 wx; wx.x = pk2(x.x, x.y); wx.y = pk2(x.z, x.w); xo[64 * j] = wx;
-                    u32x2 w; w.x = pk2(x.x * inv2 * gg.x, x.y * inv2 * gg.y); w.y = pk2(x.z * inv2 * gg.z, x.w * inv2 * gg.w); o8[64 * j] = w; }
+                u32x2* xo = (u32x2*)(XR + (size_t)mm[k] * D) + lane;
+#pragma unroll
+                for (int j = 0; j < 4; ++j) { const f32x4 x = xv[k][j]; u32x2 wx; wx.x = pk2(x.x, x.y); wx.y = pk2(x.z, x.w); xo[64 * j] = wx; }
+                if (lane == 0) INV[mm[k]] = inv2;
             }
         }
     }
@@ -719,12 +748,12 @@
     int tid = threadIdx.x, lane = tid & 63; const int wave = __builtin_amdgcn_readfirstlane(tid >> 6);
     const int G = gridDim.x, gw = blockIdx.x * NWAVES + wave, NGW = G * NWAVES;
     unsigned char* ws = a.ws;
-    bf16_t *Win_t, *Wout_t, *Wgu_t0, *Wgu_t1, *Wd_t0, *Wd_t1, *Wqkv_t, *Wo_t, *XN, *BA, *BB, *BC, *MO, *OB, *HB, *XR; float *Y, *PART; unsigned* qctr;
+    bf16_t *Win_t, *Wout_t, *Wgu_t0, *Wgu_t1, *Wd_t0, *Wd_t1, *Wqkv_t, *Wo_t, *BA, *BB, *BC, *MO, *OB, *HB, *XR; float *Y, *PART, *INV; unsigned* qctr;
 #define DERIVE() do { size_t z_ = 0; asm volatile("" : "+s"(z_)); unsigned char* w_ = a.ws + z_;     \
         Win_t = (bf16_t*)(w_ + WS_WIN); Wout_t = (bf16_t*)(w_ + WS_WOUT); Wgu_t0 = (bf16_t*)(w_ + WS_WGU0); Wgu_t1 = (bf16_t*)(w_ + WS_WGU1); \
         Wd_t0 = (bf16_t*)(w_ + WS_WD0); Wd_t1 = (bf16_t*)(w_ + WS_WD1); Wqkv_t = (bf16_t*)(w_ + WS_WQKV); Wo_t = (bf16_t*)(w_ + WS_WO); \
-        XN = (bf16_t*)(w_ + WS_XN); BA = (bf16_t*)(w_ + WS_A); BB = (bf16_t*)(w_ + WS_B); BC = (bf16_t*)(w_ + WS_C); MO = (bf16_t*)(w_ + WS_MO); OB = (bf16_t*)(w_ + WS_O); HB = BA; \
-        XR = (bf16_t*)(w_ + WS_XR); Y = a.out + O_Y; PART = (float*)(w_ + WS_PART); qctr = (unsigned*)(w_ + WS_CTL); } while (0)
+        BA = (bf16_t*)(w_ + WS_A); BB = (bf16_t*)(w_ + WS_B); BC = (bf16_t*)(w_ + WS_C); MO = (bf16_t*)(w_ + WS_MO); OB = (bf16_t*)(w_ + WS_O); HB = BA; \
+        XR = (bf16_t*)(w_ + WS_XR); Y = a.out + O_Y; PART = (float*)(w_ + WS_PART); INV = (float*)(w_ + WS_CTL + MiB); qctr = (unsigned*)(w_ + WS_CTL); } while (0)
     DERIVE(); tid = threadIdx.x; asm volatile("" : "+v"(tid)); lane = tid & 63;
     { volatile LAS unsigned* st0 = (volatile LAS unsigned*)(lds + MISC_OFF); if (tid < 16) st0[tid] = 0u; }
     __syncthreads();
@@ -738,20 +767,20 @@
         constexpr int NITEMS = 2 * I_IN + 2 * I_OUT + 2 * I_GU + 2 * I_D;
         for (int it = gw; it < NITEMS; it += NGW) {
             int r = it;
-            if (r < I_IN) { transpose_item<2>(a.conv_w_in, D, 3 * D, Win_t, scr, r, lane); continue; } r -= I_IN;
-            if (r < I_OUT) { transpose_item<0>(a.conv_w_out, D, D, Wout_t, scr, r, lane); continue; } r -= I_OUT;
-            if (r < I_GU) { transpose_item<1>(a.ffn_w_gate_up, D, 2 * DFF, Wgu_t0, scr, r, lane); continue; } r -= I_GU;
-            if (r < I_GU) { transpose_item<1>(a.ffn_w_gate_up + (size_t)D * 2 * DFF, D, 2 * DFF, Wgu_t1, scr, r, lane); continue; } r -= I_GU;
-            if (r < I_D) { transpose_item<0>(a.ffn_w_down, DFF, D, Wd_t0, scr, r, lane); continue; } r -= I_D;
-            if (r < I_D) { transpose_item<0>(a.ffn_w_down + (size_t)DFF * D, DFF, D, Wd_t1, scr, r, lane); continue; } r -= I_D;
-            if (r < I_IN) { transpose_item<0>(a.attn_w_qkv, D, 3 * D, Wqkv_t, scr, r, lane); continue; } r -= I_IN;
-            transpose_item<0>(a.attn_w_o, D, D, Wo_t, scr, r, lane);
-        }
-        for (int m = gw; m < M; m += NGW) { const float* xr = m < MP ? a.x_prompt + (size_t)m * D : a.x_sample + (size_t)(m - MP) * D; norm_row(xr, a.norm_mix_pre, XN + (size_t)m * D, lane); }
-    }
-    xcd_barrier(bar);
-    DERIVE(); tid = threadIdx.x; asm volatile("" : "+v"(tid)); lane = tid & 63;
-    { pg8::Gemm g{XN, Win_t, M, 3 * D, D, D}; pg8::StaticOrder S; S.init(M, 3 * D, G, (int)blockIdx.x); pg8::EpiConvIn E{BA, BB};
+            if (r < I_IN) { transpose_item<2>(a.conv_w_in, D, 3 * D, Win_t, scr, r, lane, a.norm_mix_pre); continue; } r -= I_IN;
+            if (r < I_OUT) { transpose_item<0>(a.conv_w_out, D, D, Wout_t, scr, r, lane, nullptr); continue; } r -= I_OUT;
+            if (r < I_GU) { transpose_item<1>(a.ffn_w_gate_up, D, 2 * DFF, Wgu_t0, scr, r, lane, a.norm_ffn_pre); continue; } r -= I_GU;
+            if (r < I_GU) { transpose_item<1>(a.ffn_w_gate_up + (size_t)D * 2 * DFF, D, 2 * DFF, Wgu_t1, scr, r, lane, a.norm_ffn_pre + D); continue; } r -= I_GU;
+            if (r < I_D) { transpose_item<0>(a.ffn_w_down, DFF, D, Wd_t0, scr, r, lane, nullptr); continue; } r -= I_D;
+            if (r < I_D) { transpose_item<0>(a.ffn_w_down + (size_t)DFF * D, DFF, D, Wd_t1, scr, r, lane, nullptr); continue; } r -= I_D;
+            if (r < I_IN) { transpose_item<0>(a.attn_w_qkv, D, 3 * D, Wqkv_t, scr, r, lane, a.norm_mix_pre + D); continue; } r -= I_IN;
+            transpose_item<0>(a.attn_w_o, D, D, Wo_t, scr, r, lane, nullptr);
+        }
+        for (int m = gw; m < M; m += NGW) { const float* xr = m < MP ? a.x_prompt + (size_t)m * D : a.x_sample + (size_t)(m - MP) * D; norm_row(xr, XR + (size_t)m * D, INV + m, lane); }
+    }
+    xcd_barrier(bar);
+    DERIVE(); tid = threadIdx.x; asm volatile("" : "+v"(tid)); lane = tid & 63;
+    { pg8::Gemm g{XR, Win_t, M, 3 * D, D, D}; pg8::StaticOrder S; S.init(M, 3 * D, G, (int)blockIdx.x); pg8::EpiConvIn E{BA, BB, INV};
       pg8::gemm_phase<pg8::EpiConvIn, pg8::StaticOrder, true, true>(lds, g, S, E); }
     xcd_barrier(bar);
     DERIVE(); tid = threadIdx.x; asm volatile("" : "+v"(tid)); lane = tid & 63;
@@ -806,10 +835,10 @@
       pg8::gemm_phase<pg8::EpiPartF32, pg8::TailOrder, true, true>(lds, g, S, E); }
     xcd_barrier(bar);
     DERIVE(); tid = threadIdx.x; asm volatile("" : "+v"(tid)); lane = tid & 63;
-    res_pass<0, 0>(a, MO, XR, XN, Y, a.norm_mix_post, a.norm_ffn_pre, PART, 4, gw, NGW, lane);
-    xcd_barrier(bar);
-    DERIVE(); tid = threadIdx.x; asm volatile("" : "+v"(tid)); lane = tid & 63;
-    { pg8::Gemm g{XN, Wgu_t0, M, 2 * DFF, D, D}; pg8::StaticOrder S; S.init(M, 2 * DFF, G, (int)blockIdx.x); pg8::EpiSwiGLU E{HB};
+    res_pass<0, 0>(a, MO, XR, INV, Y, a.norm_mix_post, PART, 4, gw, NGW, lane);
+    xcd_barrier(bar);
+    DERIVE(); tid = threadIdx.x; asm volatile("" : "+v"(tid)); lane = tid & 63;
+    { pg8::Gemm g{XR, Wgu_t0, M, 2 * DFF, D, D}; pg8::StaticOrder S; S.init(M, 2 * DFF, G, (int)blockIdx.x); pg8::EpiSwiGLU E{HB, INV};
       pg8::gemm_phase<pg8::EpiSwiGLU, pg8::StaticOrder, true, true>(lds, g, S, E); }
     xcd_barrier(bar);
     DERIVE(); tid = threadIdx.x; asm volatile("" : "+v"(tid)); lane = tid & 63;
@@ -819,12 +848,12 @@
       pg8::gemm_phase<pg8::EpiPartF32, pg8::TailOrder, true, true>(lds, g, S, E); }
     xcd_barrier(bar);
     DERIVE(); tid = threadIdx.x; asm volatile("" : "+v"(tid)); lane = tid & 63;
-    res_pass<1, 0>(a, MO, XR, XN, Y, a.norm_ffn_post, a.norm_mix_pre + D, PART, 11, gw, NGW, lane);
-    xcd_barrier(bar);
-    DERIVE(); tid = threadIdx.x; asm volatile("" : "+v"(tid)); lane = tid & 63;
-    { pg8::Gemm g{XN, Wqkv_t, M, 3 * D, D, D}; pg8::StaticOrder S; S.init(M, 3 * D, G, (int)blockIdx.x);
-      pg8::EpiBf16<0> E{BA, D, nullptr, D, (size_t)(WS_B - WS_A) / 2, QSCALE};
-      pg8::gemm_phase<pg8::EpiBf16<0>, pg8::StaticOrder, true, true>(lds, g, S, E); }
+    res_pass<1, 0>(a, MO, XR, INV, Y, a.norm_ffn_post, PART, 11, gw, NGW, lane);
+    xcd_barrier(bar);
+    DERIVE(); tid = threadIdx.x; asm volatile("" : "+v"(tid)); lane = tid & 63;
+    { pg8::Gemm g{XR, Wqkv_t, M, 3 * D, D, D}; pg8::StaticOrder S; S.init(M, 3 * D, G, (int)blockIdx.x);
+      pg8::EpiQKVs E{BA, (size_t)(WS_B - WS_A) / 2, INV, QSCALE};
+      pg8::gemm_phase<pg8::EpiQKVs, pg8::StaticOrder, true, true>(lds, g, S, E); }
     xcd_barrier(bar);
     DERIVE(); tid = threadIdx.x; asm volatile("" : "+v"(tid)); lane = tid & 63;
     {
@@ -865,10 +894,10 @@
       pg8::gemm_phase<pg8::EpiPartF32, pg8::TailOrder, true, true>(lds, g, S, E); }
     xcd_barrier(bar);
     DERIVE(); tid = threadIdx.x; asm volatile("" : "+v"(tid)); lane = tid & 63;
-    res_pass<1, 0>(a, MO, XR, XN, Y, a.norm_mix_post + D, a.norm_ffn_pre + D, PART, 4, gw, NGW, lane);
-    xcd_barrier(bar);
-    DERIVE(); tid = threadIdx.x; asm volatile("" : "+v"(tid)); lane = tid & 63;
-    { pg8::Gemm g{XN, Wgu_t1, M, 2 * DFF, D, D}; pg8::StaticOrder S; S.init(M, 2 * DFF, G, (int)blockIdx.x); pg8::EpiSwiGLU E{HB};
+    res_pass<1, 0>(a, MO, XR, INV, Y, a.norm_mix_post + D, PART, 4, gw, NGW, lane);
+    xcd_barrier(bar);
+    DERIVE(); tid = threadIdx.x; asm volatile("" : "+v"(tid)); lane = tid & 63;
+    { pg8::Gemm g{XR, Wgu_t1, M, 2 * DFF, D, D}; pg8::StaticOrder S; S.init(M, 2 * DFF, G, (int)blockIdx.x); pg8::EpiSwiGLU E{HB, INV};
       pg8::gemm_phase<pg8::EpiSwiGLU, pg8::StaticOrder, true, true>(lds, g, S, E); }
     xcd_barrier(bar);
     DERIVE(); tid = threadIdx.x; asm volatile("" : "+v"(tid)); lane = tid & 63;
@@ -878,7 +907,7 @@
       pg8::gemm_phase<pg8::EpiPartF32, pg8::TailOrder, true, true>(lds, g, S, E); }
     xcd_barrier(bar);
     DERIVE(); tid = threadIdx.x; asm volatile("" : "+v"(tid)); lane = tid & 63;
-    res_pass<1, 1>(a, MO, XR, XN, Y, a.norm_ffn_post + D, nullptr, PART, 11, gw, NGW, lane);
+    res_pass<1, 1>(a, MO, XR, INV, Y, a.norm_ffn_post + D, PART, 11, gw, NGW, lane);
 }
 
 extern "C" void kernel_launch(void* const* d_in, const int* in_sizes, int n_in, void* d_out, int out_size, void* d_ws, size_t ws_size, hipStream_t stream) {
```

Result: no change. 4.069 ms (-1.8%).
